# Performance work log

Hardware: AMD Instinct MI355X
Metric: run time of the kernel (lower is better)

## Reference

```python
"""Two consecutive layers of a conditioned hybrid autoregressive decoder trunk.

Layer 0 (even): one combined input projection whose columns are split between a
  GLA head group (gated linear attention, low-rank data-dependent decay, chunked)
  and a FoX head group (forgetting attention with QK-norm, 128-query blocks);
  head outputs are concatenated and passed through one output projection.
Layer 1 (odd): one combined input projection split between an S5 group
  (complex-diagonal MIMO state-space layer, ZOH, associative scan, GELU + GLU)
  and a gMLP spatial-gating group (causal 128x128 position mixing per head group);
  outputs concatenated into one output projection.
Every layer: adaLN-modulated RMSNorm -> mixer -> gated residual, then
  adaLN-modulated RMSNorm -> squared-ReLU MLP -> gated residual.

Inputs:  x (BATCH, SEQ, D_MODEL) float32, c (BATCH, D_MODEL) float32, parameters.
Output:  (BATCH, SEQ, D_MODEL).
"""
import math
import jax
import jax.numpy as jnp
from jax import lax
import numpy as np

D_MODEL = 1024
BATCH = 8
SEQ = 8192
DEPTH = 2

HEAD_DIM = 64
MIX_HALF = D_MODEL // 2
GLA_HEADS = MIX_HALF // HEAD_DIM
FOX_HEADS = MIX_HALF // HEAD_DIM
GLA_RANK = 16
GLA_TAU = 16.0
GLA_CHUNK = 64
FOX_BLOCK = 128
S5_GROUP_WIDTH = 16
S5_GROUPS = MIX_HALF // S5_GROUP_WIDTH
S5_STATE = 64
S5_CHUNK = 128
SGU_GROUPS = 8
SGU_GROUP_WIDTH = MIX_HALF // SGU_GROUPS
SGU_CHUNK = 128
D_FF = 4 * D_MODEL
N_EVEN = (DEPTH + 1) // 2
N_ODD = DEPTH // 2
EPS = 1e-6
EVEN_SIZES = (MIX_HALF, MIX_HALF, MIX_HALF, MIX_HALF, GLA_RANK, MIX_HALF, MIX_HALF, MIX_HALF, FOX_HEADS)
EVEN_SPLITS = tuple(int(v) for v in np.cumsum(EVEN_SIZES)[:-1])
EVEN_WIDTH = int(sum(EVEN_SIZES))
ODD_WIDTH = 3 * MIX_HALF


def _rms(x):
    x = x.astype(jnp.float32)
    return x * lax.rsqrt(jnp.mean(x * x, axis=-1, keepdims=True) + EPS)


def _gla(q, k, v, log_a):
    B, S, H, Dh = q.shape
    n = S // GLA_CHUNK

    def chunks(t):
        return t.astype(jnp.float32).reshape(B, n, GLA_CHUNK, H, Dh).transpose(1, 0, 3, 2, 4)

    q = q.astype(jnp.float32) * (Dh ** -0.5)
    mask = jnp.tril(jnp.ones((GLA_CHUNK, GLA_CHUNK), dtype=bool))

    def step(state, inp):
        qc, kc, vc, lc = inp
        bc = jnp.cumsum(lc, axis=2)
        o_inter = jnp.einsum('bhtk,bhkv->bhtv', qc * jnp.exp(bc), state)
        diff = bc[:, :, :, None, :] - bc[:, :, None, :, :]
        decay = jnp.exp(jnp.where(mask[:, :, None], diff, -jnp.inf))
        scores = jnp.einsum('bhtk,bhtsk,bhsk->bhts', qc, decay, kc)
        o = o_inter + jnp.einsum('bhts,bhsv->bhtv', scores, vc)
        b_last = bc[:, :, -1:, :]
        state = (jnp.exp(b_last[:, :, 0, :])[..., None] * state
                 + jnp.einsum('bhsk,bhsv->bhkv', kc * jnp.exp(b_last - bc), vc))
        return state, o

    state0 = jnp.zeros((B, H, Dh, Dh), jnp.float32)
    _, o = lax.scan(step, state0, (chunks(q), chunks(k), chunks(v), chunks(log_a)))
    return o.transpose(1, 0, 3, 2, 4).reshape(B, S, H, Dh)


def _fox(q, k, v, f_logit, q_gain, k_gain):
    B, S, H, Dh = q.shape
    q = (_rms(q) * q_gain).transpose(0, 2, 1, 3)
    k = (_rms(k) * k_gain).transpose(0, 2, 1, 3)
    v = v.astype(jnp.float32).transpose(0, 2, 1, 3)
    cum = jnp.cumsum(jax.nn.log_sigmoid(f_logit.astype(jnp.float32)), axis=1).transpose(0, 2, 1)
    nb = S // FOX_BLOCK
    qb = q.reshape(B, H, nb, FOX_BLOCK, Dh).transpose(2, 0, 1, 3, 4)
    cb = cum.reshape(B, H, nb, FOX_BLOCK).transpose(2, 0, 1, 3)
    pos = jnp.arange(S, dtype=jnp.int32)
    pb = pos.reshape(nb, FOX_BLOCK)
    scale = Dh ** -0.5

    def block(args):
        qi, ci, pi = args
        logits = (jnp.einsum('bhqd,bhkd->bhqk', qi, k) * scale
                  + ci[..., None] - cum[:, :, None, :])
        logits = jnp.where(pi[:, None] >= pos[None, :], logits, -jnp.inf)
        return jnp.einsum('bhqk,bhkd->bhqd', jax.nn.softmax(logits, axis=-1), v)

    out = lax.map(block, (qb, cb, pb))
    return out.transpose(1, 0, 3, 2, 4).reshape(B, S, H, Dh)


def _ssm_combine(e1, e2):
    a1r, a1i, b1r, b1i = e1
    a2r, a2i, b2r, b2i = e2
    return (a2r * a1r - a2i * a1i,
            a2r * a1i + a2i * a1r,
            a2r * b1r - a2i * b1i + b2r,
            a2r * b1i + a2i * b1r + b2i)


def _s5(u, lam_re, lam_im, log_dt, b_re, b_im, c_re, c_im, d_skip):
    B, S, _ = u.shape
    f32 = jnp.float32
    lam_re, lam_im, b_re, b_im, c_re, c_im, d_skip = (
        t.astype(f32) for t in (lam_re, lam_im, b_re, b_im, c_re, c_im, d_skip))
    dt = jnp.exp(log_dt.astype(f32))[:, None]
    mag = jnp.exp(lam_re * dt)
    ang = lam_im * dt
    abar_re = mag * jnp.cos(ang)
    abar_im = mag * jnp.sin(ang)
    den = lam_re * lam_re + lam_im * lam_im
    coef_re = ((abar_re - 1.0) * lam_re + abar_im * lam_im) / den
    coef_im = (abar_im * lam_re - (abar_re - 1.0) * lam_im) / den
    bbar_re = coef_re[..., None] * b_re - coef_im[..., None] * b_im
    bbar_im = coef_re[..., None] * b_im + coef_im[..., None] * b_re
    n = S // S5_CHUNK
    uc = u.astype(f32).reshape(B, n, S5_CHUNK, S5_GROUPS, S5_GROUP_WIDTH).transpose(1, 0, 2, 3, 4)

    def step(carry, u_chunk):
        x_re0, x_im0 = carry
        bu_re = jnp.einsum('bcgi,gpi->bcgp', u_chunk, bbar_re)
        bu_im = jnp.einsum('bcgi,gpi->bcgp', u_chunk, bbar_im)
        a_re = jnp.broadcast_to(abar_re, bu_re.shape)
        a_im = jnp.broadcast_to(abar_im, bu_re.shape)
        acc_re, acc_im, x_re, x_im = lax.associative_scan(
            _ssm_combine, (a_re, a_im, bu_re, bu_im), axis=1)
        x_re = x_re + acc_re * x_re0[:, None] - acc_im * x_im0[:, None]
        x_im = x_im + acc_re * x_im0[:, None] + acc_im * x_re0[:, None]
        y = (jnp.einsum('bcgp,gip->bcgi', x_re, c_re)
             - jnp.einsum('bcgp,gip->bcgi', x_im, c_im)
             + d_skip * u_chunk)
        return (x_re[:, -1], x_im[:, -1]), y

    zeros = jnp.zeros((B, S5_GROUPS, S5_STATE), f32)
    _, y = lax.scan(step, (zeros, zeros), uc)
    return y.transpose(1, 0, 2, 3, 4).reshape(B, S, MIX_HALF)


def _sgu(z, ln_gain, ln_bias, w_s, b_s):
    B, S, _ = z.shape
    z = jax.nn.gelu(z.astype(jnp.float32))
    u, v = z[..., :MIX_HALF], z[..., MIX_HALF:]
    mu = jnp.mean(v, axis=-1, keepdims=True)
    var = jnp.mean(jnp.square(v - mu), axis=-1, keepdims=True)
    v = (v - mu) * lax.rsqrt(var + EPS) * ln_gain + ln_bias
    n = S // SGU_CHUNK
    v = v.reshape(B, n, SGU_CHUNK, SGU_GROUPS, SGU_GROUP_WIDTH)
    mask = jnp.tril(jnp.ones((SGU_CHUNK, SGU_CHUNK), dtype=bool))
    w = jnp.where(mask[None], w_s.astype(jnp.float32), 0.0)
    mixed = jnp.einsum('gts,bnsgc->bntgc', w, v) + b_s.astype(jnp.float32).T[None, None, :, :, None]
    return u * mixed.reshape(B, S, MIX_HALF)


def _even_mixer(h, w_in, w_out, w_lr, b_lr, gla_gain, b_f, q_gain, k_gain):
    B, S, _ = h.shape
    proj = jnp.einsum('bsd,de->bse', h, w_in)
    gq, gk, gv, gg, glr, fq, fk, fv, ff = jnp.split(proj, EVEN_SPLITS, axis=-1)

    def heads(t):
        return t.reshape(B, S, -1, HEAD_DIM)

    log_a = jax.nn.log_sigmoid((jnp.einsum('bsr,re->bse', glr, w_lr) + b_lr).astype(jnp.float32)) / GLA_TAU
    o_gla = _gla(heads(gq), heads(gk), heads(gv), heads(log_a))
    o_gla = _rms(o_gla) * gla_gain * jax.nn.silu(heads(gg).astype(jnp.float32))
    o_fox = _fox(heads(fq), heads(fk), heads(fv), ff + b_f, q_gain, k_gain)
    mixed = jnp.concatenate([o_gla.reshape(B, S, -1), o_fox.reshape(B, S, -1)], axis=-1)
    return jnp.einsum('bse,ed->bsd', mixed.astype(h.dtype), w_out)


def _odd_mixer(h, w_in, w_out, lam_re, lam_im, log_dt, b_re, b_im, c_re, c_im, d_skip,
               w_glu, b_glu, ln_gain, ln_bias, w_s, b_s):
    proj = jnp.einsum('bsd,de->bse', h, w_in)
    s5_in, sgu_z = proj[..., :MIX_HALF], proj[..., MIX_HALF:]
    y = jax.nn.gelu(_s5(s5_in, lam_re, lam_im, log_dt, b_re, b_im, c_re, c_im, d_skip))
    y = y * jax.nn.sigmoid(jnp.einsum('bse,ef->bsf', y, w_glu.astype(jnp.float32)) + b_glu)
    y_sgu = _sgu(sgu_z, ln_gain, ln_bias, w_s, b_s)
    mixed = jnp.concatenate([y, y_sgu], axis=-1)
    return jnp.einsum('bse,ed->bsd', mixed.astype(h.dtype), w_out)


def setup_inputs(seed: int = 0) -> dict:
    key = jax.random.key(seed)
    ks = jax.random.split(key, 30)
    f32 = jnp.float32

    def nrm(k, shape, scale):
        return jax.random.normal(k, shape, f32) * scale

    n_idx = jnp.arange(S5_STATE, dtype=f32)
    return {
        "x": nrm(ks[0], (BATCH, SEQ, D_MODEL), 1.0),
        "c": nrm(ks[1], (BATCH, D_MODEL), 1.0),
        "ada_w": nrm(ks[2], (DEPTH, D_MODEL, 6 * D_MODEL), D_MODEL ** -0.5),
        "ada_b": nrm(ks[3], (DEPTH, 6 * D_MODEL), 0.01),
        "even_w_in": nrm(ks[4], (N_EVEN, D_MODEL, EVEN_WIDTH), D_MODEL ** -0.5),
        "even_w_out": nrm(ks[5], (N_EVEN, D_MODEL, D_MODEL), D_MODEL ** -0.5),
        "gla_w_lr": nrm(ks[6], (N_EVEN, GLA_RANK, MIX_HALF), GLA_RANK ** -0.5),
        "gla_b_lr": nrm(ks[7], (N_EVEN, MIX_HALF), 0.01),
        "gla_gain": 1.0 + nrm(ks[8], (N_EVEN, GLA_HEADS, HEAD_DIM), 0.01),
        "fox_b_f": nrm(ks[9], (N_EVEN, FOX_HEADS), 0.01),
        "fox_q_gain": 1.0 + nrm(ks[10], (N_EVEN, FOX_HEADS, HEAD_DIM), 0.01),
        "fox_k_gain": 1.0 + nrm(ks[11], (N_EVEN, FOX_HEADS, HEAD_DIM), 0.01),
        "odd_w_in": nrm(ks[12], (N_ODD, D_MODEL, ODD_WIDTH), D_MODEL ** -0.5),
        "odd_w_out": nrm(ks[13], (N_ODD, D_MODEL, D_MODEL), D_MODEL ** -0.5),
        "s5_lam_re": -0.5 + nrm(ks[14], (N_ODD, S5_GROUPS, S5_STATE), 0.01),
        "s5_lam_im": jnp.pi * n_idx + nrm(ks[15], (N_ODD, S5_GROUPS, S5_STATE), 0.01),
        "s5_log_dt": jax.random.uniform(ks[16], (N_ODD, S5_GROUPS), f32,
                                        minval=math.log(1e-3), maxval=math.log(1e-1)),
        "s5_b_re": nrm(ks[17], (N_ODD, S5_GROUPS, S5_STATE, S5_GROUP_WIDTH), (2 * S5_GROUP_WIDTH) ** -0.5),
        "s5_b_im": nrm(ks[18], (N_ODD, S5_GROUPS, S5_STATE, S5_GROUP_WIDTH), (2 * S5_GROUP_WIDTH) ** -0.5),
        "s5_c_re": nrm(ks[19], (N_ODD, S5_GROUPS, S5_GROUP_WIDTH, S5_STATE), (2 * S5_STATE) ** -0.5),
        "s5_c_im": nrm(ks[20], (N_ODD, S5_GROUPS, S5_GROUP_WIDTH, S5_STATE), (2 * S5_STATE) ** -0.5),
        "s5_d": nrm(ks[21], (N_ODD, S5_GROUPS, S5_GROUP_WIDTH), 1.0),
        "s5_w_glu": nrm(ks[22], (N_ODD, MIX_HALF, MIX_HALF), MIX_HALF ** -0.5),
        "s5_b_glu": nrm(ks[23], (N_ODD, MIX_HALF), 0.01),
        "sgu_ln_gain": 1.0 + nrm(ks[24], (N_ODD, MIX_HALF), 0.01),
        "sgu_ln_bias": nrm(ks[25], (N_ODD, MIX_HALF), 0.01),
        "sgu_w_s": nrm(ks[26], (N_ODD, SGU_GROUPS, SGU_CHUNK, SGU_CHUNK), SGU_CHUNK ** -0.5),
        "sgu_b_s": 1.0 + nrm(ks[27], (N_ODD, SGU_GROUPS, SGU_CHUNK), 0.01),
        "mlp_w1": nrm(ks[28], (DEPTH, D_MODEL, D_FF), D_MODEL ** -0.5),
        "mlp_w2": nrm(ks[29], (DEPTH, D_FF, D_MODEL), D_FF ** -0.5),
    }


def reference(x, c, ada_w, ada_b, even_w_in, even_w_out, gla_w_lr, gla_b_lr, gla_gain,
              fox_b_f, fox_q_gain, fox_k_gain, odd_w_in, odd_w_out, s5_lam_re, s5_lam_im,
              s5_log_dt, s5_b_re, s5_b_im, s5_c_re, s5_c_im, s5_d, s5_w_glu, s5_b_glu,
              sgu_ln_gain, sgu_ln_bias, sgu_w_s, sgu_b_s, mlp_w1, mlp_w2):
    c_act = jax.nn.silu(c)
    for layer in range(DEPTH):
        mod = jnp.einsum('bd,de->be', c_act, ada_w[layer]) + ada_b[layer]
        sh1, sc1, g1, sh2, sc2, g2 = jnp.split(mod.astype(jnp.float32), 6, axis=-1)
        h = (_rms(x) * (1.0 + sc1[:, None]) + sh1[:, None]).astype(x.dtype)
        i = layer // 2
        if layer % 2 == 0:
            y = _even_mixer(h, even_w_in[i], even_w_out[i], gla_w_lr[i], gla_b_lr[i], gla_gain[i],
                            fox_b_f[i], fox_q_gain[i], fox_k_gain[i])
        else:
            y = _odd_mixer(h, odd_w_in[i], odd_w_out[i], s5_lam_re[i], s5_lam_im[i], s5_log_dt[i],
                           s5_b_re[i], s5_b_im[i], s5_c_re[i], s5_c_im[i], s5_d[i], s5_w_glu[i],
                           s5_b_glu[i], sgu_ln_gain[i], sgu_ln_bias[i], sgu_w_s[i], sgu_b_s[i])
        x = x + (g1[:, None] * y).astype(x.dtype)
        h = (_rms(x) * (1.0 + sc2[:, None]) + sh2[:, None]).astype(x.dtype)
        hid = jnp.square(jax.nn.relu(jnp.einsum('bsd,df->bsf', h, mlp_w1[layer])))
        x = x + (g2[:, None] * jnp.einsum('bsf,fd->bsd', hid, mlp_w2[layer])).astype(x.dtype)
    return x
```

## Files before the change

### kernel.hip

```cpp
#include <hip/hip_runtime.h>
#include <hip/hip_cooperative_groups.h>
#include <cstdio>
namespace cg = cooperative_groups;

#define LAS __attribute__((address_space(3)))
#define GAS __attribute__((address_space(1)))
typedef unsigned short bf16_t;
typedef short bf16x8 __attribute__((ext_vector_type(8)));
typedef short bf16x4 __attribute__((ext_vector_type(4)));
typedef float f32x4 __attribute__((ext_vector_type(4)));
typedef float f32x2 __attribute__((ext_vector_type(2)));
typedef unsigned u32x4 __attribute__((ext_vector_type(4)));
typedef unsigned u32x2 __attribute__((ext_vector_type(2)));

constexpr int T = 65536, SEQ = 8192, D = 1024, FFD = 4096;
constexpr int LD0 = 3840, LD1 = 1536;
constexpr int C_GQ = 0, C_GK = 512, C_GV = 1024, C_GG = 1536, C_FQ = 2048, C_FK = 2560, C_FV = 3072, C_LR = 3584, C_FF = 3600;
constexpr float EPS = 1e-6f;
constexpr size_t MiB = 1u << 20;
constexpr size_t WS_CTL = 0, WS_WIN0 = 2 * MiB, WS_WOUT0 = 10 * MiB, WS_W1_0 = 12 * MiB, WS_W2_0 = 20 * MiB, WS_WIN1 = 28 * MiB, WS_WOUT1 = 31 * MiB,
                 WS_WGLU = 33 * MiB, WS_W1_1 = 34 * MiB, WS_W2_1 = 42 * MiB, WS_WSB = 50 * MiB, WS_MOD = 51 * MiB, WS_S5P = 52 * MiB, WS_CUM = 53 * MiB,
                 WS_H = 64 * MiB, WS_MIX = 192 * MiB, WS_BIG = 320 * MiB, WS_WB0 = 832 * MiB, WS_WB1 = 896 * MiB, WS_WB2 = 920 * MiB, WS_END = 984 * MiB;
constexpr size_t WS_PRM = 56 * MiB, WS_ROWSS = 57 * MiB  , WS_SHW = 61 * MiB  , WS_YS5 = WS_BIG + 256 * MiB;
constexpr int PR_WLR = 0, PR_BLR = 8192, PR_GGAIN = 8704, PR_BF = 9216, PR_QG = 9280, PR_KG = 9792, PR_S5D = 10304, PR_BGLU = 10816, PR_LNG = 11328, PR_LNB = 11840, PR_BS = 12352;
constexpr size_t S5_ABAR = 0, S5_BB = 16384, S5_CM = 16384 + 131072;
constexpr int LDS_BYTES = 147456;
constexpr int NT = 512;

struct Args { const float* in[30]; float* out; unsigned char* ws; };

typedef __bf16 bf16x2_t __attribute__((ext_vector_type(2)));
__device__ __forceinline__ unsigned pkbf(float lo, float hi) { f32x2 v = {lo, hi}; bf16x2_t b = __builtin_convertvector(v, bf16x2_t); return __builtin_bit_cast(unsigned, b); }
__device__ __forceinline__ float bflo(unsigned w) { return __uint_as_float(w << 16); }
__device__ __forceinline__ float bfhi(unsigned w) { return __uint_as_float(w & 0xffff0000u); }
__device__ __forceinline__ void unpack8(u32x4 w, float* f) { f[0] = bflo(w.x); f[1] = bfhi(w.x); f[2] = bflo(w.y); f[3] = bfhi(w.y); f[4] = bflo(w.z); f[5] = bfhi(w.z); f[6] = bflo(w.w); f[7] = bfhi(w.w); }
__device__ __forceinline__ float sigmoidf_(float x) { return 1.0f / (1.0f + __expf(-x)); }
__device__ __forceinline__ float siluf_(float x) { return x * sigmoidf_(x); }
__device__ __forceinline__ float gelu_tanh(float x) { const float u = 1.5957691216057308f * (x + 0.044715f * x * x * x); return x * sigmoidf_(u); }
__device__ __forceinline__ float logsig(float x) { return fminf(x, 0.f) - __logf(1.0f + __expf(-fabsf(x))); }
__device__ __forceinline__ int otid() { int t = threadIdx.x; asm volatile("" : "+v"(t)); return t; }
#define LDS_WAIT() asm volatile("s_waitcnt lgkmcnt(0)" ::: "memory")
#define BAR_LDS() do { asm volatile("s_waitcnt lgkmcnt(0)" ::: "memory"); __builtin_amdgcn_s_barrier(); asm volatile("" ::: "memory"); } while (0)
#define MFMA16(a, b, c) __builtin_amdgcn_mfma_f32_16x16x32_bf16((a), (b), (c), 0, 0, 0)
__device__ __forceinline__ bf16x8 as_bf16x8(u32x4 v) { return __builtin_bit_cast(bf16x8, v); }

namespace pg8 {
constexpr int BM = 256, BK = 64, HALF = 128, HTB = HALF * BK * 2, STAGE_BYTES = 8 * HTB, NXCD = 8, WGM = 8;
__device__ __forceinline__ int lds_byte(int r, int c) { const int st = (r >> 4) * 2 + (c >> 5), rr = r & 15, cc = c & 31, ob = rr * 64 + cc * 2; return st * 1024 + (ob ^ (((ob >> 9) & 1) << 5)); }
__device__ __forceinline__ void stage_rc(int b, int& R, int& C) { const int st = b / 1024, sb = b % 1024, swz = sb ^ (((sb >> 9) & 1) << 5); R = (st >> 1) * 16 + swz / 64; C = (st & 1) * 32 + (swz % 64) / 2; }
__device__ __forceinline__ int perm32(int rho) { const int n = rho >> 4, i = rho & 15; return 8 * (i >> 2) + 4 * n + (i & 3); }
struct Unit { int pm, pn; };
struct Gemm { const bf16_t* A; const bf16_t* Bt; int M, N, K; size_t bbatch; };
struct StaticOrder {
    int nM, nN, nwg, G, c;
    __device__ void init(int M, int N, int G_, int c_) { nM = M / BM; nN = N / BM; nwg = nM * nN; G = G_; c = c_; }
    __device__ bool next(int i, Unit& u) const {
        const long L = (long)i * G + c; if (L >= nwg) return false;
        int wgid = (int)L; { const int q = nwg / NXCD, r = nwg % NXCD, xcd = wgid % NXCD, off = wgid / NXCD; wgid = (xcd < r ? xcd * (q + 1) : r * (q + 1) + (xcd - r) * q) + off; }
        const int nig = WGM * nN, gid = wgid / nig, fm = gid * WGM, gsz = (nM - fm) < WGM ? (nM - fm) : WGM;
        u.pm = fm + ((wgid % nig) % gsz); u.pn = (wgid % nig) / gsz; return true;
    }
};

struct Epi {
    int mode, sub; GAS bf16_t* O; int ldc; const GAS float* base32; GAS float* out32; const GAS float* gate; const GAS bf16_t* Y; const GAS float* bias; GAS float* rowss; const GAS float* shw; int ldsh;
    __device__ __forceinline__ void operator()(const f32x4 (&acc)[2][2][4][2], const Unit& u, int wr, int wc, int fr, int fq) const {
        const int row0 = u.pm * BM + wr * 64 + fr, col0 = u.pn * BM + wc * 32 + 8 * fq, bidx = (u.pm * BM) >> 13;
        if (mode >= 6) {
            const GAS float* gp = gate + (size_t)bidx * 6144 + col0;
            f32x4 gg[2][2];
#pragma unroll
            for (int bj = 0; bj < 2; ++bj) { gg[bj][0] = *(const GAS f32x4*)(gp + bj * HALF); gg[bj][1] = *(const GAS f32x4*)(gp + bj * HALF + 4); }
            if (mode == 6) {
#pragma unroll
                for (int ai = 0; ai < 2; ++ai)
#pragma unroll
                    for (int mh = 0; mh < 2; ++mh) { f32x4 bb[2][2][2];
#pragma unroll
                        for (int ml = 0; ml < 2; ++ml) { const size_t off = (size_t)(row0 + ai * HALF + (2 * mh + ml) * 16) * D + col0;
#pragma unroll
                            for (int bj = 0; bj < 2; ++bj) { bb[ml][bj][0] = *(const GAS f32x4*)(base32 + off + bj * HALF); bb[ml][bj][1] = *(const GAS f32x4*)(base32 + off + bj * HALF + 4); } }
#pragma unroll
                        for (int ml = 0; ml < 2; ++ml) { const int m = 2 * mh + ml; const size_t row = (size_t)(row0 + ai * HALF + m * 16), off = row * D + col0; float ss = 0.f;
#pragma unroll
                            for (int bj = 0; bj < 2; ++bj) { const f32x4 x0 = bb[ml][bj][0] + gg[bj][0] * acc[ai][bj][m][0], x1 = bb[ml][bj][1] + gg[bj][1] * acc[ai][bj][m][1];
                                ss += (x0[0] * x0[0] + x0[1] * x0[1]) + (x0[2] * x0[2] + x0[3] * x0[3]) + (x1[0] * x1[0] + x1[1] * x1[1]) + (x1[2] * x1[2] + x1[3] * x1[3]);
                                u32x4 w; w.x = pkbf(x0[0], x0[1]); w.y = pkbf(x0[2], x0[3]); w.z = pkbf(x1[0], x1[1]); w.w = pkbf(x1[2], x1[3]); *(GAS u32x4*)(O + off + bj * HALF) = w; }
                            ss += __shfl_xor(ss, 16); ss += __shfl_xor(ss, 32); if (fq == 0) rowss[row * 16 + u.pn * 4 + wc] = ss; }
                        asm volatile("" ::: "memory"); }
            } else {
#pragma unroll
                for (int ai = 0; ai < 2; ++ai) { u32x4 bw[4][2];
#pragma unroll
                    for (int m = 0; m < 4; ++m) { const size_t off = (size_t)(row0 + ai * HALF + m * 16) * D + col0;
#pragma unroll
                        for (int bj = 0; bj < 2; ++bj) bw[m][bj] = *(const GAS u32x4*)(O + off + bj * HALF); }
#pragma unroll
                    for (int m = 0; m < 4; ++m) { const size_t row = (size_t)(row0 + ai * HALF + m * 16), off = row * D + col0; float ss = 0.f;
#pragma unroll
                        for (int bj = 0; bj < 2; ++bj) { const u32x4 t = bw[m][bj];
                            const f32x4 b0 = (f32x4){bflo(t.x), bfhi(t.x), bflo(t.y), bfhi(t.y)}, b1 = (f32x4){bflo(t.z), bfhi(t.z), bflo(t.w), bfhi(t.w)};
                            const f32x4 x0 = b0 + gg[bj][0] * acc[ai][bj][m][0], x1 = b1 + gg[bj][1] * acc[ai][bj][m][1];
                            if (mode == 8) { *(GAS f32x4*)(out32 + off + bj * HALF) = x0; *(GAS f32x4*)(out32 + off + bj * HALF + 4) = x1; }
                            else { ss += (x0[0] * x0[0] + x0[1] * x0[1]) + (x0[2] * x0[2] + x0[3] * x0[3]) + (x1[0] * x1[0] + x1[1] * x1[1]) + (x1[2] * x1[2] + x1[3] * x1[3]);
                                u32x4 w; w.x = pkbf(x0[0], x0[1]); w.y = pkbf(x0[2], x0[3]); w.z = pkbf(x1[0], x1[1]); w.w = pkbf(x1[2], x1[3]); *(GAS u32x4*)(O + off + bj * HALF) = w; } }
                        if (mode != 8) { ss += __shfl_xor(ss, 16); ss += __shfl_xor(ss, 32); if (fq == 0) rowss[row * 16 + u.pn * 4 + wc] = ss; } }
                    asm volatile("" ::: "memory"); }
            }
        } else if (mode == 3) {
#pragma unroll
            for (int bj = 0; bj < 2; ++bj) {
                const f32x4 b0 = *(const GAS f32x4*)(bias + col0 + bj * HALF), b1 = *(const GAS f32x4*)(bias + col0 + bj * HALF + 4);
#pragma unroll
                for (int ai = 0; ai < 2; ++ai)
#pragma unroll
                    for (int m = 0; m < 4; ++m) { const size_t row = (size_t)(row0 + ai * HALF + m * 16);
                        const u32x4 yw = *(const GAS u32x4*)(Y + row * 512 + col0 + bj * HALF); float y[8]; unpack8(yw, y);
                        const f32x4 v0 = acc[ai][bj][m][0] + b0, v1 = acc[ai][bj][m][1] + b1; float o[8];
#pragma unroll
                        for (int j = 0; j < 4; ++j) { o[j] = y[j] * sigmoidf_(v0[j]); o[4 + j] = y[4 + j] * sigmoidf_(v1[j]); }
                        u32x4 w; w.x = pkbf(o[0], o[1]); w.y = pkbf(o[2], o[3]); w.z = pkbf(o[4], o[5]); w.w = pkbf(o[6], o[7]);
                        *(GAS u32x4*)(O + row * D + col0 + bj * HALF) = w; asm volatile("" ::: "memory"); } }
        } else {
            const bool act2 = (sub == 2) && (u.pn >= 2);
            float rr[8]; f32x4 sb[2][2];
#pragma unroll
            for (int j = 0; j < 8; ++j) rr[j] = 1.0f;
#pragma unroll
            for (int bj = 0; bj < 2; ++bj) { sb[bj][0] = (f32x4){0.f, 0.f, 0.f, 0.f}; sb[bj][1] = sb[bj][0]; }
            if (mode == 5) {
                const int lane = fq * 16 + fr; float slot[2];
                f32x4 pp[2][4];
#pragma unroll
                for (int h = 0; h < 2; ++h) { const int li = lane + 64 * h, am = li >> 4; const size_t row = (size_t)(u.pm * BM + (am >> 2) * HALF + wr * 64 + (am & 3) * 16 + (li & 15));
                    const GAS f32x4* rp = (const GAS f32x4*)(rowss + row * 16);
#pragma unroll
                    for (int k = 0; k < 4; ++k) pp[h][k] = rp[k]; }
                const GAS float* sp = shw + (size_t)bidx * ldsh + col0;
#pragma unroll
                for (int bj = 0; bj < 2; ++bj) { sb[bj][0] = *(const GAS f32x4*)(sp + bj * HALF); sb[bj][1] = *(const GAS f32x4*)(sp + bj * HALF + 4); }
#pragma unroll
                for (int h = 0; h < 2; ++h) { const f32x4 s = (pp[h][0] + pp[h][1]) + (pp[h][2] + pp[h][3]); slot[h] = rsqrtf(((s[0] + s[1]) + (s[2] + s[3])) * (1.0f / D) + EPS); }
#pragma unroll
                for (int j = 0; j < 8; ++j) rr[j] = __shfl(slot[j >> 2], (j & 3) * 16 + fr);
            }
#pragma unroll
            for (int ai = 0; ai < 2; ++ai)
#pragma unroll
                for (int m = 0; m < 4; ++m) { const size_t row = (size_t)(row0 + ai * HALF + m * 16); GAS bf16_t* rowp = O + row * ldc + col0; const float r = rr[ai * 4 + m];
#pragma unroll
                    for (int bj = 0; bj < 2; ++bj) { f32x4 v0 = acc[ai][bj][m][0], v1 = acc[ai][bj][m][1];
                        if (mode == 5) { v0 = v0 * r + sb[bj][0]; v1 = v1 * r + sb[bj][1]; }
                        if (sub == 1) {
#pragma unroll
                            for (int j = 0; j < 4; ++j) { const float a0 = fmaxf(v0[j], 0.f), a1 = fmaxf(v1[j], 0.f); v0[j] = a0 * a0; v1[j] = a1 * a1; } }
                        if (act2) {
#pragma unroll
                            for (int j = 0; j < 4; ++j) { v0[j] = gelu_tanh(v0[j]); v1[j] = gelu_tanh(v1[j]); } }
                        u32x4 w; w.x = pkbf(v0[0], v0[1]); w.y = pkbf(v0[2], v0[3]); w.z = pkbf(v1[0], v1[1]); w.w = pkbf(v1[2], v1[3]);
                        *(GAS u32x4*)(rowp + bj * HALF) = w; }
                    asm volatile("" ::: "memory"); }
        }
    }
};

__device__ __forceinline__ void gemm_phase(LAS unsigned char* lds, const Gemm g, const StaticOrder& S, const Epi& E) {

    const int tid = otid(), wid = __builtin_amdgcn_readfirstlane(tid >> 6), lane = tid & 63, wr = wid >> 2, wc = wid & 3, fr = lane & 15, fq = lane >> 4;
    const int K = g.K, nt = K / BK;
    unsigned voffA[2], voffB[2];
#pragma unroll
    for (int i = 0; i < 2; ++i) { int R, C; stage_rc(tid * 16 + i * 8192, R, C); const int Rb = (R & ~31) + perm32(R & 31);
        voffA[i] = (unsigned)(R * K + C) * 2u; voffB[i] = (unsigned)(Rb * K + C) * 2u; }
    const size_t kstep = (size_t)(BK * 2);
    const size_t hstep = (size_t)HALF * K * 2;
    const size_t tstep = 2 * hstep;
    const unsigned ldsw = (unsigned)wid * 1024u;
    const int aoff = lds_byte(wr * 64 + fr, fq * 8), boff = lds_byte(wc * 32 + fr, fq * 8);
#define PG8_SA(b, h) (((b) * 2 + (h)) * HTB)
#define PG8_SB(b, h) ((4 + (b) * 2 + (h)) * HTB)
#define PG8_STAGE(bufoff, gbase, voff) do { _Pragma("unroll") for (int _i = 0; _i < 2; ++_i) \
        __builtin_amdgcn_global_load_lds((const unsigned*)((const char*)(gbase) + (voff)[_i]), (LAS unsigned*)(lds + (bufoff) + ldsw + _i * 8192), 16, 0, 0); } while (0)
#define PG8_LDA(dst, b, h) do { _Pragma("unroll") for (int m = 0; m < 4; ++m) _Pragma("unroll") for (int k = 0; k < 2; ++k) dst[m][k] = *(const LAS bf16x8*)(lds + PG8_SA(b, h) + aoff + m * 2048 + k * 1024); } while (0)
#define PG8_LDB(dst, b, h) do { _Pragma("unroll") for (int n = 0; n < 2; ++n) _Pragma("unroll") for (int k = 0; k < 2; ++k) dst[n][k] = *(const LAS bf16x8*)(lds + PG8_SB(b, h) + boff + n * 2048 + k * 1024); } while (0)
#define PG8_MMA(ai, bj, At, Bt) do { __builtin_amdgcn_s_setprio(1); _Pragma("unroll") for (int m = 0; m < 4; ++m) _Pragma("unroll") for (int n = 0; n < 2; ++n) _Pragma("unroll") for (int k = 0; k < 2; ++k) \
        acc[ai][bj][m][n] = __builtin_amdgcn_mfma_f32_16x16x32_bf16(Bt[n][k], At[m][k], acc[ai][bj][m][n], 0, 0, 0); __builtin_amdgcn_s_setprio(0); } while (0)
#define PG8_WAIT_V(n) asm volatile("s_waitcnt vmcnt(" #n ")" ::: "memory")
#define PG8_WAIT_L(n) asm volatile("s_waitcnt lgkmcnt(" #n ")" ::: "memory")
#define PG8_BAR __builtin_amdgcn_s_barrier()
#define PG8_SCHED __builtin_amdgcn_sched_barrier(0)
    Unit cur, nxt; int ui = 0;
    if (!S.next(0, cur)) return;
    f32x4 acc[2][2][4][2];
#pragma unroll
    for (int a = 0; a < 2; ++a)
#pragma unroll
        for (int b = 0; b < 2; ++b)
#pragma unroll
            for (int m = 0; m < 4; ++m)
#pragma unroll
                for (int n = 0; n < 2; ++n) acc[a][b][m][n] = (f32x4){0.f, 0.f, 0.f, 0.f};
    bf16x8 At[4][2], B0[2][2], B1[2][2];
    const char* cA = (const char*)g.A + (size_t)cur.pm * tstep; const char* cB = (const char*)g.Bt + (size_t)cur.pn * tstep + (size_t)(cur.pm >> 5) * g.bbatch;
    PG8_STAGE(PG8_SB(0, 0), cB, voffB); PG8_STAGE(PG8_SA(0, 0), cA, voffA); PG8_STAGE(PG8_SB(0, 1), cB + hstep, voffB); PG8_STAGE(PG8_SA(0, 1), cA + hstep, voffA);
    if (wr == 1) PG8_BAR;
    PG8_WAIT_V(4); PG8_BAR;
    PG8_STAGE(PG8_SB(1, 0), cB + kstep, voffB); PG8_STAGE(PG8_SA(1, 0), cA + kstep, voffA); PG8_STAGE(PG8_SB(1, 1), cB + hstep + kstep, voffB);
    PG8_WAIT_V(6); PG8_BAR;
    for (;;) {
        const bool has_next = S.next(ui + 1, nxt);
        const char* nA = has_next ? (const char*)g.A + (size_t)nxt.pm * tstep : cA; const char* nB = has_next ? (const char*)g.Bt + (size_t)nxt.pn * tstep + (size_t)(nxt.pm >> 5) * g.bbatch : cB;
        for (int t = 0; t < nt; t += 2) {
            const bool last = (t == nt - 2);
            const char* a1 = cA + (size_t)(t + 1) * kstep;
            const char* a2 = last ? nA : cA + (size_t)(t + 2) * kstep; const char* b2 = last ? nB : cB + (size_t)(t + 2) * kstep;
            const char* a3 = a2 + kstep; const char* b3 = b2 + kstep;
            PG8_LDB(B0, 0, 0); PG8_SCHED; PG8_LDA(At, 0, 0); PG8_STAGE(PG8_SA(1, 1), a1 + hstep, voffA);
            PG8_WAIT_L(8); PG8_BAR; PG8_WAIT_L(0); PG8_MMA(0, 0, At, B0); PG8_BAR; PG8_SCHED;
            PG8_LDB(B1, 0, 1); PG8_STAGE(PG8_SB(0, 0), b2, voffB);
            PG8_BAR; PG8_WAIT_L(0); PG8_MMA(0, 1, At, B1); PG8_BAR;
            PG8_LDA(At, 0, 1); PG8_STAGE(PG8_SA(0, 0), a2, voffA);
            PG8_BAR; PG8_WAIT_L(0); PG8_MMA(1, 0, At, B0); PG8_BAR; PG8_SCHED;
            PG8_STAGE(PG8_SB(0, 1), b2 + hstep, voffB);
            PG8_WAIT_V(6); PG8_BAR; PG8_MMA(1, 1, At, B1); PG8_BAR;
            PG8_LDB(B0, 1, 0); PG8_SCHED; PG8_LDA(At, 1, 0); PG8_STAGE(PG8_SA(0, 1), a2 + hstep, voffA);
            PG8_WAIT_L(8); PG8_BAR; PG8_WAIT_L(0); PG8_MMA(0, 0, At, B0); PG8_BAR; PG8_SCHED;
            PG8_LDB(B1, 1, 1); PG8_STAGE(PG8_SB(1, 0), b3, voffB);
            PG8_BAR; PG8_WAIT_L(0); PG8_MMA(0, 1, At, B1); PG8_BAR;
            PG8_LDA(At, 1, 1); PG8_STAGE(PG8_SA(1, 0), a3, voffA);
            PG8_BAR; PG8_WAIT_L(0); PG8_MMA(1, 0, At, B0); PG8_BAR; PG8_SCHED;
            PG8_STAGE(PG8_SB(1, 1), b3 + hstep, voffB);
            PG8_WAIT_V(6); PG8_BAR; PG8_MMA(1, 1, At, B1); PG8_BAR;
        }
        E(acc, cur, wr, wc, fr, fq);
        if (!has_next) break;
#pragma unroll
        for (int a = 0; a < 2; ++a)
#pragma unroll
            for (int b = 0; b < 2; ++b)
#pragma unroll
                for (int m = 0; m < 4; ++m)
#pragma unroll
                    for (int n = 0; n < 2; ++n) acc[a][b][m][n] = (f32x4){0.f, 0.f, 0.f, 0.f};
        cur = nxt; cA = nA; cB = nB; ++ui;
    }
    PG8_WAIT_V(0);
    if (wr == 0) PG8_BAR;
    PG8_BAR;
#undef PG8_SA
#undef PG8_SB
#undef PG8_STAGE
#undef PG8_LDA
#undef PG8_LDB
#undef PG8_MMA
#undef PG8_WAIT_V
#undef PG8_WAIT_L
#undef PG8_BAR
#undef PG8_SCHED
}

}

__device__ __forceinline__ void tr_item(const float* W, int ldw, int ncol0, int K, int nblk, bf16_t* WT, int row_off, LAS float* scr, int item, int lane) {
    const int kb = item / nblk, nb = item % nblk, k0 = 64 * kb, n0 = 32 * nb;
#pragma unroll 8
    for (int i = 0; i < 32; ++i) { const int kk = 2 * i + (lane >> 5); scr[kk * 33 + (lane & 31)] = W[(size_t)(k0 + kk) * ldw + ncol0 + n0 + (lane & 31)]; }
    LDS_WAIT();
    const int c = lane & 7;
#pragma unroll
    for (int j = 0; j < 4; ++j) { const int n = (lane >> 3) + 8 * j; const LAS float* s = scr + (8 * c) * 33 + n;
        u32x4 o; o.x = pkbf(s[0 * 33], s[1 * 33]); o.y = pkbf(s[2 * 33], s[3 * 33]); o.z = pkbf(s[4 * 33], s[5 * 33]); o.w = pkbf(s[6 * 33], s[7 * 33]);
        *(u32x4*)(WT + (size_t)(row_off + n0 + n) * K + k0 + 8 * c) = o; }
    LDS_WAIT();
}

__device__ __forceinline__ void p0_prologue(const Args& a, LAS unsigned char* lds) {
    const int tid = otid(), lane = tid & 63, wave = __builtin_amdgcn_readfirstlane(tid >> 6);
    unsigned char* ws = a.ws;
    if (blockIdx.x < 192) {
        LAS float* cact = (LAS float*)lds;
        LAS float* red = (LAS float*)(lds + 32768);
        const float* c = a.in[1];
        for (int i = tid; i < 8192; i += NT) cact[i] = siluf_(c[i]);
        __syncthreads();
        const int item = blockIdx.x, layer = item / 96, e = 64 * (item % 96) + lane;
        const float* wp = a.in[2] + (size_t)layer * D * 6144 + e;
        float acc[8];
#pragma unroll
        for (int b = 0; b < 8; ++b) acc[b] = 0.f;
        for (int k0 = wave * 128; k0 < wave * 128 + 128; k0 += 8) {
            float wv[8];
#pragma unroll
            for (int i = 0; i < 8; ++i) wv[i] = wp[(size_t)(k0 + i) * 6144];
#pragma unroll
            for (int i = 0; i < 8; ++i)
#pragma unroll
                for (int b = 0; b < 8; ++b) acc[b] += cact[b * 1024 + k0 + i] * wv[i];
        }
#pragma unroll
        for (int b = 0; b < 8; ++b) red[(wave * 8 + b) * 64 + lane] = acc[b];
        __syncthreads();
        { const int b = tid >> 6; float s = 0.f;
#pragma unroll
          for (int w = 0; w < 8; ++w) s += red[(w * 8 + b) * 64 + lane];
          ((float*)(ws + WS_MOD))[(size_t)(layer * 8 + b) * 6144 + e] = s + a.in[3][layer * 6144 + e]; }
        __syncthreads();
    }
    {
        LAS float* scr = (LAS float*)(lds + wave * 16384);
        const int gw = blockIdx.x * 8 + wave, NGW = gridDim.x * 8;
        constexpr int I0 = 16 * 64, I1 = 16 * 48, I2 = 16 * 32, I3 = 16 * 128, I4 = 64 * 32, I5 = 16 * 48, I6 = 16 * 32, I7 = 8 * 16, I8 = I3, I9 = I4;
        constexpr int NIT = I0 + I1 + I2 + I3 + I4 + I5 + I6 + I7 + I8 + I9;
        for (int it = gw; it < NIT; it += NGW) {
            int r = it;
            if (r < I0) { tr_item(a.in[4], 3608, 0, 1024, 64, (bf16_t*)(ws + WS_WIN0), 0, scr, r, lane); continue; } r -= I0;
            if (r < I1) { tr_item(a.in[4], 3608, 2064, 1024, 48, (bf16_t*)(ws + WS_WIN0), 2048, scr, r, lane); continue; } r -= I1;
            if (r < I2) { tr_item(a.in[5], 1024, 0, 1024, 32, (bf16_t*)(ws + WS_WOUT0), 0, scr, r, lane); continue; } r -= I2;
            if (r < I3) { tr_item(a.in[28], 4096, 0, 1024, 128, (bf16_t*)(ws + WS_W1_0), 0, scr, r, lane); continue; } r -= I3;
            if (r < I4) { tr_item(a.in[29], 1024, 0, 4096, 32, (bf16_t*)(ws + WS_W2_0), 0, scr, r, lane); continue; } r -= I4;
            if (r < I5) { tr_item(a.in[12], 1536, 0, 1024, 48, (bf16_t*)(ws + WS_WIN1), 0, scr, r, lane); continue; } r -= I5;
            if (r < I6) { tr_item(a.in[13], 1024, 0, 1024, 32, (bf16_t*)(ws + WS_WOUT1), 0, scr, r, lane); continue; } r -= I6;
            if (r < I7) { tr_item(a.in[22], 512, 0, 512, 16, (bf16_t*)(ws + WS_WGLU), 0, scr, r, lane); continue; } r -= I7;
            if (r < I8) { tr_item(a.in[28] + (size_t)D * FFD, 4096, 0, 1024, 128, (bf16_t*)(ws + WS_W1_1), 0, scr, r, lane); continue; } r -= I8;
            tr_item(a.in[29] + (size_t)D * FFD, 1024, 0, 4096, 32, (bf16_t*)(ws + WS_W2_1), 0, scr, r, lane);
        }
    }
    {
        if (blockIdx.x == 0 && tid == 0) { unsigned* ctl = (unsigned*)(ws + WS_CTL); __hip_atomic_store(ctl, 0u, __ATOMIC_RELAXED, __HIP_MEMORY_SCOPE_AGENT); __hip_atomic_store(ctl + 64, 0u, __ATOMIC_RELAXED, __HIP_MEMORY_SCOPE_AGENT); }
        const int gt = blockIdx.x * NT + tid, NGT = gridDim.x * NT;
        bf16_t* win0 = (bf16_t*)(ws + WS_WIN0);
        for (int i = gt; i < 256 * 1024; i += NGT) { const int n = i >> 10, k = i & 1023; float v = 0.f;
            if (n < 16) v = a.in[4][(size_t)k * 3608 + 2048 + n]; else if (n < 24) v = a.in[4][(size_t)k * 3608 + 3600 + (n - 16)];
            win0[(size_t)(3584 + n) * 1024 + k] = (bf16_t)(pkbf(v, 0.f) & 0xffffu); }
        bf16_t* wsb = (bf16_t*)(ws + WS_WSB);
        for (int i = gt; i < 8 * 128 * 128; i += NGT) { const int t = (i >> 7) & 127, s = i & 127; const float v = (s <= t) ? a.in[26][i] : 0.f; wsb[i] = (bf16_t)(pkbf(v, 0.f) & 0xffffu); }
        { float* prm = (float*)(ws + WS_PRM);
          for (int i = gt; i < 8192; i += NGT) prm[PR_WLR + i] = a.in[6][i];
          for (int i = gt; i < 1024; i += NGT) prm[PR_BS + i] = a.in[27][i];
          for (int i = gt; i < 512; i += NGT) { prm[PR_BLR + i] = a.in[7][i]; prm[PR_GGAIN + i] = a.in[8][i]; prm[PR_QG + i] = a.in[10][i]; prm[PR_KG + i] = a.in[11][i]; prm[PR_S5D + i] = a.in[21][i];
              prm[PR_BGLU + i] = a.in[23][i]; prm[PR_LNG + i] = a.in[24][i]; prm[PR_LNB + i] = a.in[25][i]; }
          for (int i = gt; i < 8; i += NGT) prm[PR_BF + i] = a.in[9][i]; }
        float* abar = (float*)(ws + WS_S5P + S5_ABAR); bf16_t* Bb = (bf16_t*)(ws + WS_S5P + S5_BB); bf16_t* Cm = (bf16_t*)(ws + WS_S5P + S5_CM);
        for (int i = gt; i < 32 * 64; i += NGT) { const int g = i >> 6, p = i & 63;
            const float lr = a.in[14][i], li = a.in[15][i], dt = expf(a.in[16][g]);
            const float mag = expf(lr * dt), ang = li * dt, ar = mag * cosf(ang), ai = mag * sinf(ang), den = lr * lr + li * li;
            const float cr = ((ar - 1.0f) * lr + ai * li) / den, ci = (ai * lr - (ar - 1.0f) * li) / den;
            abar[2 * i] = ar; abar[2 * i + 1] = ai;
            for (int k = 0; k < 16; ++k) { const float br = a.in[17][(size_t)i * 16 + k], bi = a.in[18][(size_t)i * 16 + k];
                Bb[((size_t)g * 128 + p) * 16 + k] = (bf16_t)(pkbf(cr * br - ci * bi, 0.f) & 0xffffu);
                Bb[((size_t)g * 128 + 64 + p) * 16 + k] = (bf16_t)(pkbf(cr * bi + ci * br, 0.f) & 0xffffu); } }
        for (int i = gt; i < 32 * 16 * 64; i += NGT) { const int gi = i >> 6, p = i & 63;
            Cm[(size_t)gi * 128 + p] = (bf16_t)(pkbf(a.in[19][i], 0.f) & 0xffffu); Cm[(size_t)gi * 128 + 64 + p] = (bf16_t)(pkbf(-a.in[20][i], 0.f) & 0xffffu); }
    }
}

__device__ __forceinline__ void norm_phase(const float* x, const float* mod, int off_sh, int off_sc, bf16_t* H) {
    const int tid_ = otid(); const int lane = tid_ & 63, gw = blockIdx.x * 8 + (tid_ >> 6), NGW = gridDim.x * 8;
    for (int m = gw; m < T; m += NGW) {
        const GAS f32x4* xr = (const GAS f32x4*)(x + (size_t)m * D) + lane;
        const GAS float* mp = (const GAS float*)mod + (size_t)(m >> 13) * 6144;
        f32x4 v[4]; float s = 0.f;
#pragma unroll
        for (int j = 0; j < 4; ++j) { v[j] = xr[64 * j]; s += (v[j].x * v[j].x + v[j].y * v[j].y) + (v[j].z * v[j].z + v[j].w * v[j].w); }
#pragma unroll
        for (int o = 1; o < 64; o <<= 1) s += __shfl_xor(s, o);
        const float r = rsqrtf(s * (1.0f / D) + EPS);
        GAS u32x2* o8 = (GAS u32x2*)(H + (size_t)m * D) + lane;
#pragma unroll
        for (int j = 0; j < 4; ++j) { const f32x4 sc = *((const GAS f32x4*)(mp + off_sc) + lane + 64 * j), sh = *((const GAS f32x4*)(mp + off_sh) + lane + 64 * j);
            const f32x4 y = v[j] * r * (sc + 1.0f) + sh; u32x2 w; w.x = pkbf(y.x, y.y); w.y = pkbf(y.z, y.w); o8[64 * j] = w; }
    }
}

__device__ __forceinline__ void prep_phase(unsigned char* ws, LAS unsigned char* lds) {
    const int tid = otid(), lane = tid & 63, wave = tid >> 6;
    const GAS float* mod = (const GAS float*)(ws + WS_MOD);
    LAS float* sc = (LAS float*)lds; LAS float* sh = (LAS float*)(lds + 32768);
    for (int site = 0; site < 3; ++site) {
        const int N = (site == 1) ? LD1 : FFD, layer = site ? 1 : 0, osc = (site == 1) ? 1024 : 4096, osh = (site == 1) ? 0 : 3072;
        const GAS bf16_t* Wt = (const GAS bf16_t*)(ws + (site == 0 ? WS_W1_0 : site == 1 ? WS_WIN1 : WS_W1_1));
        GAS bf16_t* WB = (GAS bf16_t*)(ws + (site == 0 ? WS_WB0 : site == 1 ? WS_WB1 : WS_WB2));
        GAS float* shw = (GAS float*)(ws + WS_SHW) + (size_t)site * 8 * 4096;
        __syncthreads();
        for (int i = tid; i < 8192; i += NT) { const int b = i >> 10, k = i & 1023; const GAS float* mp = mod + (size_t)(layer * 8 + b) * 6144; sc[i] = 1.0f + mp[osc + k]; sh[i] = mp[osh + k]; }
        __syncthreads();
        for (int n = blockIdx.x * 8 + wave; n < N; n += gridDim.x * 8) {
            const u32x4 w0 = *(const GAS u32x4*)(Wt + (size_t)n * D + 16 * lane), w1 = *(const GAS u32x4*)(Wt + (size_t)n * D + 16 * lane + 8);
            float wv[16]; unpack8(w0, wv); unpack8(w1, wv + 8);
#pragma unroll 1
            for (int b = 0; b < 8; ++b) { float o[16]; float dot = 0.f;
#pragma unroll
                for (int i4 = 0; i4 < 4; ++i4) { const f32x4 s4 = *(const LAS f32x4*)(sc + b * 1024 + 16 * lane + 4 * i4), h4 = *(const LAS f32x4*)(sh + b * 1024 + 16 * lane + 4 * i4);
#pragma unroll
                    for (int j = 0; j < 4; ++j) { o[4 * i4 + j] = wv[4 * i4 + j] * s4[j]; dot += wv[4 * i4 + j] * h4[j]; } }
                u32x4 p0, p1; p0.x = pkbf(o[0], o[1]); p0.y = pkbf(o[2], o[3]); p0.z = pkbf(o[4], o[5]); p0.w = pkbf(o[6], o[7]); p1.x = pkbf(o[8], o[9]); p1.y = pkbf(o[10], o[11]); p1.z = pkbf(o[12], o[13]); p1.w = pkbf(o[14], o[15]);
                GAS bf16_t* dst = WB + ((size_t)b * N + n) * D + 16 * lane; *(GAS u32x4*)dst = p0; *(GAS u32x4*)(dst + 8) = p1;
#pragma unroll
                for (int o2 = 1; o2 < 64; o2 <<= 1) dot += __shfl_xor(dot, o2);
                if (lane == 0) shw[(size_t)b * N + n] = dot; }
        }
    }
}

__device__ __forceinline__ void cum_phase(unsigned char* ws, LAS unsigned char* lds) {
    if (blockIdx.x >= 8) return;
    const int b = blockIdx.x, tid = otid(), lane = tid & 63, wave = tid >> 6;
    const bf16_t* P0 = (const bf16_t*)(ws + WS_BIG); float* cum = (float*)(ws + WS_CUM);
    LAS float* wt = (LAS float*)lds;
    float bf[8];
#pragma unroll
    for (int h = 0; h < 8; ++h) bf[h] = ((const float*)(ws + WS_PRM))[PR_BF + h];
    float run[8];
#pragma unroll
    for (int h = 0; h < 8; ++h) run[h] = 0.f;
    const size_t m0 = (size_t)b * SEQ + 16 * tid;
    for (int i = 0; i < 16; ++i) { const u32x4 w = *(const u32x4*)(P0 + (m0 + i) * LD0 + C_FF); float f[8]; unpack8(w, f);
#pragma unroll
        for (int h = 0; h < 8; ++h) run[h] += logsig(f[h] + bf[h]); }
    float incl[8];
#pragma unroll
    for (int h = 0; h < 8; ++h) { float v = run[h];
#pragma unroll
        for (int d = 1; d < 64; d <<= 1) { const float o = __shfl_up(v, d); if (lane >= d) v += o; }
        incl[h] = v; }
    if (lane == 63) {
#pragma unroll
        for (int h = 0; h < 8; ++h) wt[wave * 8 + h] = incl[h]; }
    __syncthreads();
    float off[8];
#pragma unroll
    for (int h = 0; h < 8; ++h) { float o = incl[h] - run[h]; for (int w = 0; w < wave; ++w) o += wt[w * 8 + h]; off[h] = o; }
    for (int i = 0; i < 16; ++i) { const u32x4 w = *(const u32x4*)(P0 + (m0 + i) * LD0 + C_FF); float f[8]; unpack8(w, f);
#pragma unroll
        for (int h = 0; h < 8; ++h) { off[h] += logsig(f[h] + bf[h]); cum[(size_t)(b * 8 + h) * SEQ + 16 * tid + i] = off[h]; } }
}

__device__ __forceinline__ int q_next(unsigned* ctr, LAS int* slot) {
    __syncthreads();
    if (threadIdx.x == 0) *slot = (int)atomicAdd(ctr, 1u);
    __syncthreads();
    return *slot;
}

__device__ __forceinline__ void gla_item(unsigned char* ws, LAS unsigned char* lds, int b, int h) {
    const int tid = otid(), lane = tid & 63, w = __builtin_amdgcn_readfirstlane(tid >> 6), c = lane & 15, q = lane >> 4;
    const GAS bf16_t* P0 = (const GAS bf16_t*)(ws + WS_BIG); GAS bf16_t* MIX = (GAS bf16_t*)(ws + WS_MIX); const GAS float* prm = (const GAS float*)(ws + WS_PRM);
    LAS bf16_t* Qp = (LAS bf16_t*)(lds); LAS bf16_t* Kp = (LAS bf16_t*)(lds + 9216); LAS bf16_t* Kt = (LAS bf16_t*)(lds + 18432); LAS bf16_t* Vt = (LAS bf16_t*)(lds + 27648);
    LAS bf16_t* Pm = (LAS bf16_t*)(lds + 36864); LAS bf16_t* St = (LAS bf16_t*)(lds + 46080); LAS float* dec = (LAS float*)(lds + 55296);
    LAS float* wl = (LAS float*)(lds + 55552); LAS float* blr = (LAS float*)(lds + 59648);
    for (int i = tid; i < 2304; i += NT) ((LAS unsigned*)St)[i] = 0u;
    for (int i = tid; i < 1024; i += NT) wl[i] = prm[PR_WLR + (i >> 6) * 512 + 64 * h + (i & 63)];
    if (tid < 64) blr[tid] = prm[PR_BLR + 64 * h + tid];
    float gain[16];
#pragma unroll
    for (int vi = 0; vi < 4; ++vi)
#pragma unroll
        for (int j = 0; j < 4; ++j) gain[vi * 4 + j] = prm[PR_GGAIN + h * 64 + 16 * vi + 4 * q + j];
    f32x4 sacc[4];
#pragma unroll
    for (int vi = 0; vi < 4; ++vi) sacc[vi] = (f32x4){0.f, 0.f, 0.f, 0.f};
    const size_t rowbase = (size_t)b * SEQ;
    u32x4 rq, rk, rv, rl0, rl1;
    { const GAS bf16_t* p = P0 + (rowbase + lane) * LD0; rq = *(const GAS u32x4*)(p + C_GQ + 64 * h + 8 * w); rk = *(const GAS u32x4*)(p + C_GK + 64 * h + 8 * w); rv = *(const GAS u32x4*)(p + C_GV + 64 * h + 8 * w);
      rl0 = *(const GAS u32x4*)(p + C_LR); rl1 = *(const GAS u32x4*)(p + C_LR + 8); }
    __syncthreads();
    for (int ch = 0; ch < 128; ++ch) {
        {
            float glr[16]; unpack8(rl0, glr); unpack8(rl1, glr + 8);
            f32x4 z0 = *(const LAS f32x4*)(blr + 8 * w), z1 = *(const LAS f32x4*)(blr + 8 * w + 4);
#pragma unroll
            for (int r = 0; r < 16; ++r) { const f32x4 w0 = *(const LAS f32x4*)(wl + r * 64 + 8 * w), w1 = *(const LAS f32x4*)(wl + r * 64 + 8 * w + 4); z0 += w0 * glr[r]; z1 += w1 * glr[r]; }
            float bc[8];
#pragma unroll
            for (int j = 0; j < 4; ++j) { bc[j] = logsig(z0[j]) * 0.0625f; bc[4 + j] = logsig(z1[j]) * 0.0625f; }
#pragma unroll
            for (int d = 1; d < 64; d <<= 1) {
#pragma unroll
                for (int j = 0; j < 8; ++j) { const float o = __shfl_up(bc[j], d); if (lane >= d) bc[j] += o; } }
            float qf[8], kf[8]; unpack8(rq, qf); unpack8(rk, kf);
            float qp[8], kp[8], kpp[8], bl[8];
#pragma unroll
            for (int j = 0; j < 8; ++j) { bl[j] = __shfl(bc[j], 63); qp[j] = qf[j] * 0.125f * __expf(bc[j]); kp[j] = kf[j] * __expf(-bc[j]); kpp[j] = kf[j] * __expf(bl[j] - bc[j]); }
            u32x4 wq, wk; wq.x = pkbf(qp[0], qp[1]); wq.y = pkbf(qp[2], qp[3]); wq.z = pkbf(qp[4], qp[5]); wq.w = pkbf(qp[6], qp[7]);
            wk.x = pkbf(kp[0], kp[1]); wk.y = pkbf(kp[2], kp[3]); wk.z = pkbf(kp[4], kp[5]); wk.w = pkbf(kp[6], kp[7]);
            *(LAS u32x4*)(Qp + lane * 72 + 8 * w) = wq; *(LAS u32x4*)(Kp + lane * 72 + 8 * w) = wk;
            const unsigned vv[4] = {rv.x, rv.y, rv.z, rv.w};
#pragma unroll
            for (int j = 0; j < 8; ++j) { Kt[(8 * w + j) * 72 + lane] = (bf16_t)(pkbf(kpp[j], 0.f) & 0xffffu); Vt[(8 * w + j) * 72 + lane] = (bf16_t)((j & 1) ? (vv[j >> 1] >> 16) : (vv[j >> 1] & 0xffffu)); }
            if (lane == 63) {
#pragma unroll
                for (int j = 0; j < 8; ++j) dec[8 * w + j] = __expf(bl[j]); }
        }
        if (ch + 1 < 128) { const GAS bf16_t* p = P0 + (rowbase + 64 * (ch + 1) + lane) * LD0; rq = *(const GAS u32x4*)(p + C_GQ + 64 * h + 8 * w); rk = *(const GAS u32x4*)(p + C_GK + 64 * h + 8 * w); rv = *(const GAS u32x4*)(p + C_GV + 64 * h + 8 * w);
            rl0 = *(const GAS u32x4*)(p + C_LR); rl1 = *(const GAS u32x4*)(p + C_LR + 8); }
        BAR_LDS();
        f32x4 oacc[4];
        {
            const int ti = w & 3;
            const bf16x8 qf0 = *(const LAS bf16x8*)(Qp + (16 * ti + c) * 72 + 8 * q), qf1 = *(const LAS bf16x8*)(Qp + (16 * ti + c) * 72 + 8 * q + 32);
#pragma unroll
            for (int u = 0; u < 2; ++u) { const int si = 2 * (w >> 2) + u; f32x4 acc = (f32x4){0.f, 0.f, 0.f, 0.f};
                if (si <= ti) { const bf16x8 k0 = *(const LAS bf16x8*)(Kp + (16 * si + c) * 72 + 8 * q), k1 = *(const LAS bf16x8*)(Kp + (16 * si + c) * 72 + 8 * q + 32);
                    acc = MFMA16(k0, qf0, acc); acc = MFMA16(k1, qf1, acc);
#pragma unroll
                    for (int j = 0; j < 4; ++j) if (16 * si + 4 * q + j > 16 * ti + c) acc[j] = 0.f; }
                u32x2 pw; pw.x = pkbf(acc[0], acc[1]); pw.y = pkbf(acc[2], acc[3]);
                *(LAS u32x2*)(Pm + (16 * ti + c) * 72 + 16 * si + 4 * q) = pw; }
            if (w < 4) {
#pragma unroll
                for (int vi = 0; vi < 4; ++vi) { const bf16x8 s0 = *(const LAS bf16x8*)(St + (16 * vi + c) * 72 + 8 * q), s1 = *(const LAS bf16x8*)(St + (16 * vi + c) * 72 + 8 * q + 32);
                    f32x4 acc = (f32x4){0.f, 0.f, 0.f, 0.f}; acc = MFMA16(s0, qf0, acc); acc = MFMA16(s1, qf1, acc); oacc[vi] = acc; } }
        }
        BAR_LDS();
        if (w < 4) {
            const bf16x8 p0 = *(const LAS bf16x8*)(Pm + (16 * w + c) * 72 + 8 * q), p1 = *(const LAS bf16x8*)(Pm + (16 * w + c) * 72 + 8 * q + 32);
            float ssq = 0.f;
#pragma unroll
            for (int vi = 0; vi < 4; ++vi) { const bf16x8 v0 = *(const LAS bf16x8*)(Vt + (16 * vi + c) * 72 + 8 * q), v1 = *(const LAS bf16x8*)(Vt + (16 * vi + c) * 72 + 8 * q + 32);
                oacc[vi] = MFMA16(v0, p0, oacc[vi]); oacc[vi] = MFMA16(v1, p1, oacc[vi]);
#pragma unroll
                for (int j = 0; j < 4; ++j) ssq += oacc[vi][j] * oacc[vi][j]; }
            ssq += __shfl_xor(ssq, 16); ssq += __shfl_xor(ssq, 32);
            const float r = rsqrtf(ssq * (1.0f / 64.0f) + EPS);
            const size_t m = rowbase + 64 * ch + 16 * w + c;
#pragma unroll
            for (int vi = 0; vi < 4; ++vi) { const u32x2 gw = *(const GAS u32x2*)(P0 + m * LD0 + C_GG + 64 * h + 16 * vi + 4 * q);
                const float g0 = bflo(gw.x), g1 = bfhi(gw.x), g2 = bflo(gw.y), g3 = bfhi(gw.y);
                u32x2 ow; ow.x = pkbf(oacc[vi][0] * r * gain[vi * 4 + 0] * siluf_(g0), oacc[vi][1] * r * gain[vi * 4 + 1] * siluf_(g1));
                ow.y = pkbf(oacc[vi][2] * r * gain[vi * 4 + 2] * siluf_(g2), oacc[vi][3] * r * gain[vi * 4 + 3] * siluf_(g3));
                *(GAS u32x2*)(MIX + m * D + 64 * h + 16 * vi + 4 * q) = ow; }
        } else {
            const int ki = w - 4;
            const f32x4 d4 = *(const LAS f32x4*)(dec + 16 * ki + 4 * q);
            const bf16x8 k0 = *(const LAS bf16x8*)(Kt + (16 * ki + c) * 72 + 8 * q), k1 = *(const LAS bf16x8*)(Kt + (16 * ki + c) * 72 + 8 * q + 32);
#pragma unroll
            for (int vi = 0; vi < 4; ++vi) { const bf16x8 v0 = *(const LAS bf16x8*)(Vt + (16 * vi + c) * 72 + 8 * q), v1 = *(const LAS bf16x8*)(Vt + (16 * vi + c) * 72 + 8 * q + 32);
                f32x4 s = sacc[vi] * d4; s = MFMA16(k0, v0, s); s = MFMA16(k1, v1, s); sacc[vi] = s;
                u32x2 sw; sw.x = pkbf(s[0], s[1]); sw.y = pkbf(s[2], s[3]);
                *(LAS u32x2*)(St + (16 * vi + c) * 72 + 16 * ki + 4 * q) = sw; }
        }
        BAR_LDS();
    }
}

__device__ __forceinline__ void fox_item(unsigned char* ws, LAS unsigned char* lds, int b, int h, int qi) {
    const int tid = otid(), lane = tid & 63, w = __builtin_amdgcn_readfirstlane(tid >> 6), c = lane & 15, q = lane >> 4;
    const GAS bf16_t* P0 = (const GAS bf16_t*)(ws + WS_BIG); GAS bf16_t* MIX = (GAS bf16_t*)(ws + WS_MIX);
    const GAS float* cumb = (const GAS float*)(ws + WS_CUM) + (size_t)(b * 8 + h) * SEQ;
    LAS bf16_t* Kn = (LAS bf16_t*)(lds); LAS bf16_t* Vt = (LAS bf16_t*)(lds + 9216); LAS float* cumk = (LAS float*)(lds + 18432);
    const GAS float* gq = (const GAS float*)(ws + WS_PRM) + PR_QG + h * 64; const GAS float* gk = (const GAS float*)(ws + WS_PRM) + PR_KG + h * 64;
    float mq = fabsf(gq[lane]), mk = fabsf(gk[lane]);
#pragma unroll
    for (int o = 1; o < 64; o <<= 1) { mq = fmaxf(mq, __shfl_xor(mq, o)); mk = fmaxf(mk, __shfl_xor(mk, o)); }
    const float B2 = 16.0f * mq * mk * 1.001f;
    const int t0 = 128 * qi, t = t0 + 16 * w + c; const size_t rowbase = (size_t)b * SEQ, m = rowbase + t;
    const float cum_t0 = cumb[t0], cum_t = cumb[t];
    bf16x8 qf[2];
    { const u32x4 r0 = *(const GAS u32x4*)(P0 + m * LD0 + C_FQ + 64 * h + 8 * q), r1 = *(const GAS u32x4*)(P0 + m * LD0 + C_FQ + 64 * h + 8 * q + 32);
      float f[16]; unpack8(r0, f); unpack8(r1, f + 8); float ss = 0.f;
#pragma unroll
      for (int e = 0; e < 16; ++e) ss += f[e] * f[e];
      ss += __shfl_xor(ss, 16); ss += __shfl_xor(ss, 32);
      const float r = rsqrtf(ss * (1.0f / 64.0f) + EPS) * 0.125f;
#pragma unroll
      for (int kk = 0; kk < 2; ++kk) { float g[8];
#pragma unroll
          for (int e = 0; e < 8; ++e) g[e] = f[8 * kk + e] * r * gq[8 * q + 32 * kk + e];
          u32x4 pw; pw.x = pkbf(g[0], g[1]); pw.y = pkbf(g[2], g[3]); pw.z = pkbf(g[4], g[5]); pw.w = pkbf(g[6], g[7]); qf[kk] = as_bf16x8(pw); } }
    f32x4 oacc[4];
#pragma unroll
    for (int di = 0; di < 4; ++di) oacc[di] = (f32x4){0.f, 0.f, 0.f, 0.f};
    float mrun = -1e30f, lpart = 0.f;
    const int srow = tid >> 3, dc = tid & 7;
    float gkr[8];
#pragma unroll
    for (int e = 0; e < 8; ++e) gkr[e] = gk[8 * dc + e];
    int j = 2 * qi + 1;
    u32x4 rk, rv; float rc;
    { const size_t ms = rowbase + 64 * j + srow; rk = *(const GAS u32x4*)(P0 + ms * LD0 + C_FK + 64 * h + 8 * dc); rv = *(const GAS u32x4*)(P0 + ms * LD0 + C_FV + 64 * h + 8 * dc); rc = cumb[64 * j + srow]; }
    for (;;) {
        { float f[8]; unpack8(rk, f); float ss = 0.f;
#pragma unroll
          for (int e = 0; e < 8; ++e) ss += f[e] * f[e];
          ss += __shfl_xor(ss, 1); ss += __shfl_xor(ss, 2); ss += __shfl_xor(ss, 4);
          const float r = rsqrtf(ss * (1.0f / 64.0f) + EPS);
#pragma unroll
          for (int e = 0; e < 8; ++e) f[e] = f[e] * r * gkr[e];
          u32x4 pw; pw.x = pkbf(f[0], f[1]); pw.y = pkbf(f[2], f[3]); pw.z = pkbf(f[4], f[5]); pw.w = pkbf(f[6], f[7]);
          *(LAS u32x4*)(Kn + srow * 72 + 8 * dc) = pw;
          const unsigned vv[4] = {rv.x, rv.y, rv.z, rv.w};
#pragma unroll
          for (int e = 0; e < 8; ++e) Vt[(8 * dc + e) * 72 + srow] = (bf16_t)((e & 1) ? (vv[e >> 1] >> 16) : (vv[e >> 1] & 0xffffu));
          if (dc == 0) cumk[srow] = rc; }
        const int jn = j - 1;
        bool cont = jn >= 0;
        if (cont && jn < 2 * qi) cont = (B2 + cum_t0 - cumb[64 * jn + 63]) >= -110.0f;
        if (cont) { const size_t ms = rowbase + 64 * jn + srow; rk = *(const GAS u32x4*)(P0 + ms * LD0 + C_FK + 64 * h + 8 * dc); rv = *(const GAS u32x4*)(P0 + ms * LD0 + C_FV + 64 * h + 8 * dc); rc = cumb[64 * jn + srow]; }
        BAR_LDS();
        if (!(j == 2 * qi + 1 && w < 4)) {
            float sv[4][4]; float mx = -1e30f;
#pragma unroll
            for (int si = 0; si < 4; ++si) { f32x4 acc = (f32x4){0.f, 0.f, 0.f, 0.f};
                const bf16x8 k0 = *(const LAS bf16x8*)(Kn + (16 * si + c) * 72 + 8 * q), k1 = *(const LAS bf16x8*)(Kn + (16 * si + c) * 72 + 8 * q + 32);
                acc = MFMA16(k0, qf[0], acc); acc = MFMA16(k1, qf[1], acc);
                const f32x4 ck = *(const LAS f32x4*)(cumk + 16 * si + 4 * q);
#pragma unroll
                for (int jj = 0; jj < 4; ++jj) { float lg = acc[jj] + (cum_t - ck[jj]); if (j >= 2 * qi && (64 * j + 16 * si + 4 * q + jj) > t) lg = -1e30f; sv[si][jj] = lg; mx = fmaxf(mx, lg); } }
            mx = fmaxf(mx, __shfl_xor(mx, 16)); mx = fmaxf(mx, __shfl_xor(mx, 32));
            const float mnew = fmaxf(mrun, mx), alpha = __expf(mrun - mnew); mrun = mnew;
            float ps = 0.f;
#pragma unroll
            for (int si = 0; si < 4; ++si)
#pragma unroll
                for (int jj = 0; jj < 4; ++jj) { sv[si][jj] = __expf(sv[si][jj] - mnew); ps += sv[si][jj]; }
            lpart = lpart * alpha + ps;
#pragma unroll
            for (int di = 0; di < 4; ++di) oacc[di] *= alpha;
#pragma unroll
            for (int kk = 0; kk < 2; ++kk) { u32x4 pw; pw.x = pkbf(sv[2 * kk][0], sv[2 * kk][1]); pw.y = pkbf(sv[2 * kk][2], sv[2 * kk][3]); pw.z = pkbf(sv[2 * kk + 1][0], sv[2 * kk + 1][1]); pw.w = pkbf(sv[2 * kk + 1][2], sv[2 * kk + 1][3]);
                const bf16x8 pf = as_bf16x8(pw);
#pragma unroll
                for (int di = 0; di < 4; ++di) { const u32x2 va = *(const LAS u32x2*)(Vt + (16 * di + c) * 72 + 32 * kk + 4 * q), vb = *(const LAS u32x2*)(Vt + (16 * di + c) * 72 + 32 * kk + 16 + 4 * q);
                    u32x4 vw; vw.x = va.x; vw.y = va.y; vw.z = vb.x; vw.w = vb.y; oacc[di] = MFMA16(as_bf16x8(vw), pf, oacc[di]); } }
        }
        BAR_LDS();
        if (!cont) break;
        j = jn;
    }
    float l = lpart; l += __shfl_xor(l, 16); l += __shfl_xor(l, 32);
    const float inv = 1.0f / l;
#pragma unroll
    for (int di = 0; di < 4; ++di) { u32x2 ow; ow.x = pkbf(oacc[di][0] * inv, oacc[di][1] * inv); ow.y = pkbf(oacc[di][2] * inv, oacc[di][3] * inv);
        *(GAS u32x2*)(MIX + m * D + 512 + 64 * h + 16 * di + 4 * q) = ow; }
}

__device__ __forceinline__ void s5_item(unsigned char* ws, LAS unsigned char* lds, int b, int g) {
    const int tid = otid(), lane = tid & 63, w = __builtin_amdgcn_readfirstlane(tid >> 6), c = lane & 15, q = lane >> 4;
    const GAS bf16_t* P1 = (const GAS bf16_t*)(ws + WS_BIG); GAS bf16_t* YS = (GAS bf16_t*)(ws + WS_YS5);
    const GAS float* abar = (const GAS float*)(ws + WS_S5P + S5_ABAR); const GAS bf16_t* Bb = (const GAS bf16_t*)(ws + WS_S5P + S5_BB); const GAS bf16_t* Cm = (const GAS bf16_t*)(ws + WS_S5P + S5_CM);
    LAS float* bu = (LAS float*)(lds + w * 12800); LAS bf16_t* xs = (LAS bf16_t*)(lds + w * 12800 + 8448); LAS float* E = (LAS float*)(lds + 102400);
    const float ar = abar[(g * 64 + lane) * 2], ai = abar[(g * 64 + lane) * 2 + 1];
    float pr = ar, pi = ai;
#pragma unroll
    for (int i = 0; i < 10; ++i) { const float nr = pr * pr - pi * pi, ni = 2.0f * pr * pi; pr = nr; pi = ni; }
    bf16x8 bfr[8], cfr[4];
    const bf16x8 zero8 = (bf16x8){0, 0, 0, 0, 0, 0, 0, 0};
#pragma unroll
    for (int pt = 0; pt < 8; ++pt) bfr[pt] = (q < 2) ? *(const GAS bf16x8*)(Bb + ((size_t)(g * 128 + 16 * pt + c)) * 16 + 8 * q) : zero8;
#pragma unroll
    for (int kk = 0; kk < 4; ++kk) cfr[kk] = *(const GAS bf16x8*)(Cm + (size_t)(g * 16 + c) * 128 + 32 * kk + 8 * q);
    float dsk[4];
#pragma unroll
    for (int j = 0; j < 4; ++j) dsk[j] = ((const GAS float*)(ws + WS_PRM))[PR_S5D + g * 16 + 4 * q + j];
    float xr = 0.f, xi = 0.f;
    for (int pass = 0; pass < 2; ++pass) {
        const size_t mbase = (size_t)b * SEQ + 1024 * w + c;
        bf16x8 uf_n = (q < 2) ? *(const GAS bf16x8*)(P1 + mbase * LD1 + 16 * g + 8 * q) : zero8;
        u32x2 uw_n = *(const GAS u32x2*)(P1 + mbase * LD1 + 16 * g + 4 * q);
        for (int sc = 0; sc < 64; ++sc) {
            const size_t m = mbase + 16 * sc;
            const bf16x8 uf = uf_n; const u32x2 uw = uw_n;
            if (sc + 1 < 64) { const size_t mn = m + 16;
                uf_n = (q < 2) ? *(const GAS bf16x8*)(P1 + mn * LD1 + 16 * g + 8 * q) : zero8; uw_n = *(const GAS u32x2*)(P1 + mn * LD1 + 16 * g + 4 * q); }
#pragma unroll
            for (int pt = 0; pt < 8; ++pt) { f32x4 acc = (f32x4){0.f, 0.f, 0.f, 0.f}; acc = MFMA16(bfr[pt], uf, acc); *(LAS f32x4*)(bu + c * 132 + 16 * pt + 4 * q) = acc; }
            LDS_WAIT();
#pragma unroll
            for (int tt = 0; tt < 16; ++tt) { const float br = bu[tt * 132 + lane], bi = bu[tt * 132 + 64 + lane];
                const float nr = ar * xr - ai * xi + br, ni = ar * xi + ai * xr + bi; xr = nr; xi = ni;
                if (pass) { xs[tt * 136 + lane] = (bf16_t)(pkbf(xr, 0.f) & 0xffffu); xs[tt * 136 + 64 + lane] = (bf16_t)(pkbf(xi, 0.f) & 0xffffu); } }
            if (pass) {
                LDS_WAIT();
                f32x4 acc = (f32x4){0.f, 0.f, 0.f, 0.f};
#pragma unroll
                for (int kk = 0; kk < 4; ++kk) { const bf16x8 xf = *(const LAS bf16x8*)(xs + c * 136 + 32 * kk + 8 * q); acc = MFMA16(cfr[kk], xf, acc); }
                const float y0 = gelu_tanh(acc[0] + dsk[0] * bflo(uw.x)), y1 = gelu_tanh(acc[1] + dsk[1] * bfhi(uw.x)), y2 = gelu_tanh(acc[2] + dsk[2] * bflo(uw.y)), y3 = gelu_tanh(acc[3] + dsk[3] * bfhi(uw.y));
                u32x2 ow; ow.x = pkbf(y0, y1); ow.y = pkbf(y2, y3);
                *(GAS u32x2*)(YS + m * 512 + 16 * g + 4 * q) = ow;
            }
            LDS_WAIT();
        }
        if (pass == 0) {
            E[w * 128 + lane] = xr; E[w * 128 + 64 + lane] = xi;
            __syncthreads();
            float cr = 0.f, ci = 0.f;
            for (int w2 = 0; w2 < w; ++w2) { const float er = E[w2 * 128 + lane], ei = E[w2 * 128 + 64 + lane]; const float nr = pr * cr - pi * ci + er, ni = pr * ci + pi * cr + ei; cr = nr; ci = ni; }
            xr = cr; xi = ci;
        }
    }
}

__device__ __forceinline__ void sgu_item(unsigned char* ws, LAS unsigned char* lds, int b, int n) {
    const int tid = otid(), lane = tid & 63, w = __builtin_amdgcn_readfirstlane(tid >> 6), c = lane & 15, q = lane >> 4;
    const GAS bf16_t* P1 = (const GAS bf16_t*)(ws + WS_BIG); GAS bf16_t* MIX = (GAS bf16_t*)(ws + WS_MIX); const GAS bf16_t* wsb = (const GAS bf16_t*)(ws + WS_WSB);
    LAS bf16_t* Vt = (LAS bf16_t*)lds;
    const size_t m0 = (size_t)b * SEQ + 128 * n;
    {
        const int s = tid >> 2, qq = tid & 3; const GAS bf16_t* vp = P1 + (m0 + s) * LD1 + 1024 + 128 * qq;
        u32x4 rv[16]; float sum = 0.f, ssq = 0.f;
#pragma unroll
        for (int i = 0; i < 16; ++i) { rv[i] = *(const GAS u32x4*)(vp + 8 * i); float f[8]; unpack8(rv[i], f);
#pragma unroll
            for (int e = 0; e < 8; ++e) { sum += f[e]; ssq += f[e] * f[e]; } }
        sum += __shfl_xor(sum, 1); sum += __shfl_xor(sum, 2); ssq += __shfl_xor(ssq, 1); ssq += __shfl_xor(ssq, 2);
        const float mu = sum * (1.0f / 512.0f), var = fmaxf(ssq * (1.0f / 512.0f) - mu * mu, 0.f), rstd = rsqrtf(var + EPS);
        const GAS float* lg = (const GAS float*)(ws + WS_PRM) + PR_LNG + 128 * qq; const GAS float* lb = (const GAS float*)(ws + WS_PRM) + PR_LNB + 128 * qq;
#pragma unroll
        for (int i = 0; i < 16; ++i) { float f[8]; unpack8(rv[i], f);
            const f32x4 g0 = *(const GAS f32x4*)(lg + 8 * i), g1 = *(const GAS f32x4*)(lg + 8 * i + 4), b0 = *(const GAS f32x4*)(lb + 8 * i), b1 = *(const GAS f32x4*)(lb + 8 * i + 4);
#pragma unroll
            for (int e = 0; e < 8; ++e) { const float gg = e < 4 ? g0[e & 3] : g1[e & 3], bb = e < 4 ? b0[e & 3] : b1[e & 3]; const float y = (f[e] - mu) * rstd * gg + bb;
                Vt[(128 * qq + 8 * i + e) * 136 + s] = (bf16_t)(pkbf(y, 0.f) & 0xffffu); } }
    }
    __syncthreads();
    const int nk = (w >> 1) + 1; const int trow = 16 * w + c; const size_t m = m0 + trow;
    for (int g = 0; g < 8; ++g) {
        f32x4 acc[4];
#pragma unroll
        for (int ct = 0; ct < 4; ++ct) acc[ct] = (f32x4){0.f, 0.f, 0.f, 0.f};
        for (int kk = 0; kk < nk; ++kk) { const bf16x8 wf = *(const GAS bf16x8*)(wsb + ((size_t)g * 128 + trow) * 128 + 32 * kk + 8 * q);
#pragma unroll
            for (int ct = 0; ct < 4; ++ct) { const bf16x8 vf = *(const LAS bf16x8*)(Vt + (64 * g + 16 * ct + c) * 136 + 32 * kk + 8 * q); acc[ct] = MFMA16(vf, wf, acc[ct]); } }
        const float bs = ((const GAS float*)(ws + WS_PRM))[PR_BS + g * 128 + trow];
#pragma unroll
        for (int ct = 0; ct < 4; ++ct) { const u32x2 uw = *(const GAS u32x2*)(P1 + m * LD1 + 512 + 64 * g + 16 * ct + 4 * q);
            u32x2 ow; ow.x = pkbf(bflo(uw.x) * (acc[ct][0] + bs), bfhi(uw.x) * (acc[ct][1] + bs)); ow.y = pkbf(bflo(uw.y) * (acc[ct][2] + bs), bfhi(uw.y) * (acc[ct][3] + bs));
            *(GAS u32x2*)(MIX + m * D + 512 + 64 * g + 16 * ct + 4 * q) = ow; }
    }
}

__device__ __forceinline__ void grid_bar(unsigned* bar, unsigned k) {
    asm volatile("s_waitcnt vmcnt(0) lgkmcnt(0)" ::: "memory");
    __syncthreads();
    if (threadIdx.x == 0) {
        const unsigned target = (k + 1u) * gridDim.x;
        __builtin_amdgcn_fence(__ATOMIC_RELEASE, "agent"); asm volatile("s_waitcnt vmcnt(0)" ::: "memory");
        __hip_atomic_fetch_add(bar, 1u, __ATOMIC_RELAXED, __HIP_MEMORY_SCOPE_AGENT);
        while (__hip_atomic_load(bar, __ATOMIC_RELAXED, __HIP_MEMORY_SCOPE_AGENT) < target) __builtin_amdgcn_s_sleep(1);
        __builtin_amdgcn_fence(__ATOMIC_ACQUIRE, "agent"); asm volatile("s_waitcnt vmcnt(0)" ::: "memory");
    }
    __syncthreads();
}
#define GSYNC(k) grid_bar((unsigned*)(a.ws + WS_CTL) + 128, (unsigned)(k))
__global__ void __launch_bounds__(NT, 2) mega_fwd(Args a) {
    extern __shared__ __attribute__((aligned(16))) unsigned char lds_raw[];
    LAS unsigned char* lds = (LAS unsigned char*)lds_raw;
    cg::grid_group grid = cg::this_grid();
    LAS int* slot = (LAS int*)(lds + LDS_BYTES - 64);
    grid.sync();
#ifndef NO_P0
    p0_prologue(a, lds);
#endif
    GSYNC(0);
    unsigned char* const ws0 = a.ws; const float* const x00 = a.in[0]; float* const xout0 = a.out;
    unsigned kb = 1;
    for (int ph = 1; ph <= 16; ++ph) {
        if (ph == 6 || ph == 9 || ph == 14) continue;
        unsigned char* ws = ws0; const float* x0 = x00; float* xout = xout0;
        asm volatile("" : "+s"(ws), "+s"(x0), "+s"(xout));

        const float* mod = (const float*)(ws + WS_MOD);
        bf16_t* H = (bf16_t*)(ws + WS_H); bf16_t* MIX = (bf16_t*)(ws + WS_MIX); bf16_t* BIG = (bf16_t*)(ws + WS_BIG);
        unsigned* ctl = (unsigned*)(ws + WS_CTL);
        const int layer = ph >= 9;
        const GAS float* modl = (const GAS float*)mod + (size_t)layer * 8 * 6144;
        GAS float* rowss = (GAS float*)(ws + WS_ROWSS); const GAS float* shw = (const GAS float*)(ws + WS_SHW);
        pg8::Gemm g{nullptr, nullptr, T, 0, 0, 0}; pg8::Epi E{0, 0, nullptr, 0, nullptr, nullptr, nullptr, nullptr, nullptr, nullptr, nullptr, 0};
        switch (ph) {
        case 1: norm_phase(x0, mod, 0, 1024, H); prep_phase(ws, lds); break;
        case 3: cum_phase(ws, lds); break;
        case 4:
            for (;;) { const int it = q_next(ctl, slot); if (it >= 64 + 4096) break;
                if (it < 64) gla_item(ws, lds, it >> 3, it & 7); else { const int f = it - 64; fox_item(ws, lds, f >> 9, (f >> 6) & 7, f & 63); } }
            break;
        case 11:
            for (;;) { const int it = q_next(ctl + 64, slot); if (it >= 256 + 512) break;
                if (it < 256) s5_item(ws, lds, it >> 5, it & 31); else { const int f = it - 256; sgu_item(ws, lds, f >> 6, f & 63); } }
            break;
        case 2: g.A = H; g.Bt = (const bf16_t*)(ws + WS_WIN0); g.N = LD0; g.K = D; E.mode = 0; E.O = (GAS bf16_t*)BIG; E.ldc = LD0; break;
        case 5: g.A = MIX; g.Bt = (const bf16_t*)(ws + WS_WOUT0); g.N = D; g.K = D; E.mode = 6; E.O = (GAS bf16_t*)H; E.base32 = (const GAS float*)x0; E.gate = modl + 2048; E.rowss = rowss; break;
        case 7: g.A = H; g.Bt = (const bf16_t*)(ws + WS_WB0); g.bbatch = (size_t)FFD * D * 2; g.N = FFD; g.K = D; E.mode = 5; E.sub = 1; E.O = (GAS bf16_t*)BIG; E.ldc = FFD; E.rowss = rowss; E.shw = shw; E.ldsh = FFD; break;
        case 8: g.A = BIG; g.Bt = (const bf16_t*)(ws + WS_W2_0); g.N = D; g.K = FFD; E.mode = 7; E.O = (GAS bf16_t*)H; E.gate = modl + 5120; E.rowss = rowss; break;
        case 10: g.A = H; g.Bt = (const bf16_t*)(ws + WS_WB1); g.bbatch = (size_t)LD1 * D * 2; g.N = LD1; g.K = D; E.mode = 5; E.sub = 2; E.O = (GAS bf16_t*)BIG; E.ldc = LD1; E.rowss = rowss; E.shw = shw + 8 * 4096; E.ldsh = LD1; break;
        case 12: g.A = (const bf16_t*)(ws + WS_YS5); g.Bt = (const bf16_t*)(ws + WS_WGLU); g.N = 512; g.K = 512; E.mode = 3; E.O = (GAS bf16_t*)MIX; E.Y = (const GAS bf16_t*)(ws + WS_YS5); E.bias = (const GAS float*)(ws + WS_PRM) + PR_BGLU; break;
        case 13: g.A = MIX; g.Bt = (const bf16_t*)(ws + WS_WOUT1); g.N = D; g.K = D; E.mode = 7; E.O = (GAS bf16_t*)H; E.gate = modl + 2048; E.rowss = rowss; break;
        case 15: g.A = H; g.Bt = (const bf16_t*)(ws + WS_WB2); g.bbatch = (size_t)FFD * D * 2; g.N = FFD; g.K = D; E.mode = 5; E.sub = 1; E.O = (GAS bf16_t*)BIG; E.ldc = FFD; E.rowss = rowss; E.shw = shw + 16 * 4096; E.ldsh = FFD; break;
        case 16: g.A = BIG; g.Bt = (const bf16_t*)(ws + WS_W2_1); g.N = D; g.K = FFD; E.mode = 8; E.O = (GAS bf16_t*)H; E.out32 = (GAS float*)xout; E.gate = modl + 5120; break;
        default: break;
        }
        if (g.K != 0) { pg8::StaticOrder S; S.init(T, g.N, gridDim.x, blockIdx.x); pg8::gemm_phase(lds, g, S, E); }
        if (ph != 16) { GSYNC(kb); ++kb; }
    }
}

extern "C" void kernel_launch(void* const* d_in, const int* in_sizes, int n_in, void* d_out, int out_size, void* d_ws, size_t ws_size, hipStream_t stream) {
    static int grid = 0;
    if (grid == 0) {
        if (n_in != 30 || out_size != T * D || ws_size < WS_END) { fprintf(stderr, "kernel_launch: unexpected shapes (n_in %d out %d ws %zu)\n", n_in, out_size, ws_size); grid = -1; return; }
        int dev = 0, cus = 0, per_cu = 0;
        hipGetDevice(&dev); hipDeviceGetAttribute(&cus, hipDeviceAttributeMultiprocessorCount, dev);
        hipFuncSetAttribute((const void*)mega_fwd, hipFuncAttributeMaxDynamicSharedMemorySize, LDS_BYTES);
        hipOccupancyMaxActiveBlocksPerMultiprocessor(&per_cu, (const void*)mega_fwd, NT, LDS_BYTES);
        if (per_cu < 1) { fprintf(stderr, "kernel_launch: occupancy query says %d blocks/CU\n", per_cu); per_cu = 1; }
        grid = cus * 1;
        (void)hipGetLastError();
    }
    if (grid < 0) return;
    (void)hipMemsetAsync((char*)d_ws + WS_CTL, 0, 4096, stream);
    Args a{};
    for (int i = 0; i < 30; ++i) a.in[i] = (const float*)d_in[i];
    a.out = (float*)d_out; a.ws = (unsigned char*)d_ws;
    void* args[] = {&a};
    hipError_t e = hipLaunchCooperativeKernel((const void*)mega_fwd, dim3(grid), dim3(NT), args, LDS_BYTES, stream);
    if (e != hipSuccess) fprintf(stderr, "cooperative launch failed: %s (grid %d)\n", hipGetErrorString(e), grid);
}
```

Before: 4.788 ms.

## Rebalance mixer phase: precompute GLA decay cumsums, batch FoX items, fold weight prep

The low-rank GLA decay cumsum moves out of the serial GLA chunk loop into cum_phase, where blocks 8 and up compute it in parallel and write it to a workspace buffer. The GLA loop then just loads those values and prefetches its gate values. FoX items now each cover four query blocks, and the skip bound is found up front with a ballot over per-block cumulative decay instead of being tested step by step. The adaLN weight-folding prep moves from the norm phase into the mixer work queue as extra items to fill idle blocks. Other changes: a waitcnt after the GEMM epilogue, an unused ldsbase variable, and a REPEAT_PH debug loop. These add workspace traffic and more complex scheduling.

```diff
diff --git a/kernel.hip b/kernel.hip
--- a/kernel.hip
+++ b/kernel.hip
@@ -177,6 +177,7 @@
     const size_t tstep = 2 * hstep;
     const unsigned ldsw = (unsigned)wid * 1024u;
     const int aoff = lds_byte(wr * 64 + fr, fq * 8), boff = lds_byte(wc * 32 + fr, fq * 8);
+    const unsigned ldsbase = (unsigned)(unsigned long)lds;
 #define PG8_SA(b, h) (((b) * 2 + (h)) * HTB)
 #define PG8_SB(b, h) ((4 + (b) * 2 + (h)) * HTB)
 #define PG8_STAGE(bufoff, gbase, voff) do { _Pragma("unroll") for (int _i = 0; _i < 2; ++_i) \
@@ -233,6 +234,7 @@
             PG8_WAIT_V(6); PG8_BAR; PG8_MMA(1, 1, At, B1); PG8_BAR;
         }
         E(acc, cur, wr, wc, fr, fq);
+        __builtin_amdgcn_s_waitcnt(0x0F70);
         if (!has_next) break;
 #pragma unroll
         for (int a = 0; a < 2; ++a)
@@ -372,38 +374,64 @@
     }
 }
 
-__device__ __forceinline__ void prep_phase(unsigned char* ws, LAS unsigned char* lds) {
+__device__ __forceinline__ void prep_item(unsigned char* ws, LAS unsigned char* lds, int item) {
     const int tid = otid(), lane = tid & 63, wave = tid >> 6;
     const GAS float* mod = (const GAS float*)(ws + WS_MOD);
     LAS float* sc = (LAS float*)lds; LAS float* sh = (LAS float*)(lds + 32768);
-    for (int site = 0; site < 3; ++site) {
-        const int N = (site == 1) ? LD1 : FFD, layer = site ? 1 : 0, osc = (site == 1) ? 1024 : 4096, osh = (site == 1) ? 0 : 3072;
-        const GAS bf16_t* Wt = (const GAS bf16_t*)(ws + (site == 0 ? WS_W1_0 : site == 1 ? WS_WIN1 : WS_W1_1));
-        GAS bf16_t* WB = (GAS bf16_t*)(ws + (site == 0 ? WS_WB0 : site == 1 ? WS_WB1 : WS_WB2));
-        GAS float* shw = (GAS float*)(ws + WS_SHW) + (size_t)site * 8 * 4096;
+    const int site = item < 64 ? 0 : (item < 88 ? 1 : 2), rb = item < 64 ? item : (item < 88 ? item - 64 : item - 88);
+    const int N = (site == 1) ? LD1 : FFD, layer = site ? 1 : 0, osc = (site == 1) ? 1024 : 4096, osh = (site == 1) ? 0 : 3072;
+    const GAS bf16_t* Wt = (const GAS bf16_t*)(ws + (site == 0 ? WS_W1_0 : site == 1 ? WS_WIN1 : WS_W1_1));
+    GAS bf16_t* WB = (GAS bf16_t*)(ws + (site == 0 ? WS_WB0 : site == 1 ? WS_WB1 : WS_WB2));
+    GAS float* shw = (GAS float*)(ws + WS_SHW) + (size_t)site * 8 * 4096;
+    for (int i = tid; i < 8192; i += NT) { const int b = i >> 10, k = i & 1023; const GAS float* mp = mod + (size_t)(layer * 8 + b) * 6144; sc[i] = 1.0f + mp[osc + k]; sh[i] = mp[osh + k]; }
+    __syncthreads();
+    for (int n = 64 * rb + wave; n < 64 * rb + 64; n += 8) {
+        const u32x4 w0 = *(const GAS u32x4*)(Wt + (size_t)n * D + 16 * lane), w1 = *(const GAS u32x4*)(Wt + (size_t)n * D + 16 * lane + 8);
+        float wv[16]; unpack8(w0, wv); unpack8(w1, wv + 8);
+#pragma unroll 1
+        for (int b = 0; b < 8; ++b) { float o[16]; float dot = 0.f;
+#pragma unroll
+            for (int i4 = 0; i4 < 4; ++i4) { const f32x4 s4 = *(const LAS f32x4*)(sc + b * 1024 + 16 * lane + 4 * i4), h4 = *(const LAS f32x4*)(sh + b * 1024 + 16 * lane + 4 * i4);
+#pragma unroll
+                for (int j = 0; j < 4; ++j) { o[4 * i4 + j] = wv[4 * i4 + j] * s4[j]; dot += wv[4 * i4 + j] * h4[j]; } }
+            u32x4 p0, p1; p0.x = pkbf(o[0], o[1]); p0.y = pkbf(o[2], o[3]); p0.z = pkbf(o[4], o[5]); p0.w = pkbf(o[6], o[7]); p1.x = pkbf(o[8], o[9]); p1.y = pkbf(o[10], o[11]); p1.z = pkbf(o[12], o[13]); p1.w = pkbf(o[14], o[15]);
+            GAS bf16_t* dst = WB + ((size_t)b * N + n) * D + 16 * lane; *(GAS u32x4*)dst = p0; *(GAS u32x4*)(dst + 8) = p1;
+#pragma unroll
+            for (int o2 = 1; o2 < 64; o2 <<= 1) dot += __shfl_xor(dot, o2);
+            if (lane == 0) shw[(size_t)b * N + n] = dot; }
+    }
+}
+
+__device__ __forceinline__ void cum_phase(unsigned char* ws, LAS unsigned char* lds) {
+    if (blockIdx.x >= 8) {
+        const int tid = otid(), lane = tid & 63, w = __builtin_amdgcn_readfirstlane(tid >> 6);
+        const GAS bf16_t* P0 = (const GAS bf16_t*)(ws + WS_BIG); GAS float* BC = (GAS float*)(ws + WS_H); const GAS float* prm = (const GAS float*)(ws + WS_PRM);
+        LAS float* wl = (LAS float*)lds; LAS float* blr = (LAS float*)(lds + 32768);
+        for (int i = tid; i < 8192; i += NT) wl[i] = prm[PR_WLR + i];
+        blr[tid] = prm[PR_BLR + tid];
         __syncthreads();
-        for (int i = tid; i < 8192; i += NT) { const int b = i >> 10, k = i & 1023; const GAS float* mp = mod + (size_t)(layer * 8 + b) * 6144; sc[i] = 1.0f + mp[osc + k]; sh[i] = mp[osh + k]; }
-        __syncthreads();
-        for (int n = blockIdx.x * 8 + wave; n < N; n += gridDim.x * 8) {
-            const u32x4 w0 = *(const GAS u32x4*)(Wt + (size_t)n * D + 16 * lane), w1 = *(const GAS u32x4*)(Wt + (size_t)n * D + 16 * lane + 8);
-            float wv[16]; unpack8(w0, wv); unpack8(w1, wv + 8);
+        for (int item = blockIdx.x - 8; item < T / 64; item += gridDim.x - 8) {
+            const size_t m = (size_t)item * 64 + lane;
+            const u32x4 rl0 = *(const GAS u32x4*)(P0 + m * LD0 + C_LR), rl1 = *(const GAS u32x4*)(P0 + m * LD0 + C_LR + 8);
+            float glr[16]; unpack8(rl0, glr); unpack8(rl1, glr + 8);
 #pragma unroll 1
-            for (int b = 0; b < 8; ++b) { float o[16]; float dot = 0.f;
-#pragma unroll
-                for (int i4 = 0; i4 < 4; ++i4) { const f32x4 s4 = *(const LAS f32x4*)(sc + b * 1024 + 16 * lane + 4 * i4), h4 = *(const LAS f32x4*)(sh + b * 1024 + 16 * lane + 4 * i4);
-#pragma unroll
-                    for (int j = 0; j < 4; ++j) { o[4 * i4 + j] = wv[4 * i4 + j] * s4[j]; dot += wv[4 * i4 + j] * h4[j]; } }
-                u32x4 p0, p1; p0.x = pkbf(o[0], o[1]); p0.y = pkbf(o[2], o[3]); p0.z = pkbf(o[4], o[5]); p0.w = pkbf(o[6], o[7]); p1.x = pkbf(o[8], o[9]); p1.y = pkbf(o[10], o[11]); p1.z = pkbf(o[12], o[13]); p1.w = pkbf(o[14], o[15]);
-                GAS bf16_t* dst = WB + ((size_t)b * N + n) * D + 16 * lane; *(GAS u32x4*)dst = p0; *(GAS u32x4*)(dst + 8) = p1;
-#pragma unroll
-                for (int o2 = 1; o2 < 64; o2 <<= 1) dot += __shfl_xor(dot, o2);
-                if (lane == 0) shw[(size_t)b * N + n] = dot; }
-        }
-    }
-}
-
-__device__ __forceinline__ void cum_phase(unsigned char* ws, LAS unsigned char* lds) {
-    if (blockIdx.x >= 8) return;
+            for (int h = 0; h < 8; ++h) {
+                f32x4 z0 = *(const LAS f32x4*)(blr + 64 * h + 8 * w), z1 = *(const LAS f32x4*)(blr + 64 * h + 8 * w + 4);
+#pragma unroll
+                for (int r = 0; r < 16; ++r) { const f32x4 w0 = *(const LAS f32x4*)(wl + r * 512 + 64 * h + 8 * w), w1 = *(const LAS f32x4*)(wl + r * 512 + 64 * h + 8 * w + 4); z0 += w0 * glr[r]; z1 += w1 * glr[r]; }
+                float bc[8];
+#pragma unroll
+                for (int j = 0; j < 4; ++j) { bc[j] = logsig(z0[j]) * 0.0625f; bc[4 + j] = logsig(z1[j]) * 0.0625f; }
+#pragma unroll
+                for (int d = 1; d < 64; d <<= 1) {
+#pragma unroll
+                    for (int j = 0; j < 8; ++j) { const float o = __shfl_up(bc[j], d); if (lane >= d) bc[j] += o; } }
+                GAS float* dst = BC + m * 512 + 64 * h + 8 * w;
+                *(GAS f32x4*)dst = (f32x4){bc[0], bc[1], bc[2], bc[3]}; *(GAS f32x4*)(dst + 4) = (f32x4){bc[4], bc[5], bc[6], bc[7]};
+            }
+        }
+        return;
+    }
     const int b = blockIdx.x, tid = otid(), lane = tid & 63, wave = tid >> 6;
     const bf16_t* P0 = (const bf16_t*)(ws + WS_BIG); float* cum = (float*)(ws + WS_CUM);
     LAS float* wt = (LAS float*)lds;
@@ -444,13 +472,11 @@
 
 __device__ __forceinline__ void gla_item(unsigned char* ws, LAS unsigned char* lds, int b, int h) {
     const int tid = otid(), lane = tid & 63, w = __builtin_amdgcn_readfirstlane(tid >> 6), c = lane & 15, q = lane >> 4;
-    const GAS bf16_t* P0 = (const GAS bf16_t*)(ws + WS_BIG); GAS bf16_t* MIX = (GAS bf16_t*)(ws + WS_MIX); const GAS float* prm = (const GAS float*)(ws + WS_PRM);
+    const GAS bf16_t* P0 = (const GAS bf16_t*)(ws + WS_BIG); GAS bf16_t* MIX = (GAS bf16_t*)(ws + WS_MIX); const GAS float* BC = (const GAS float*)(ws + WS_H); const GAS float* prm = (const GAS float*)(ws + WS_PRM);
     LAS bf16_t* Qp = (LAS bf16_t*)(lds); LAS bf16_t* Kp = (LAS bf16_t*)(lds + 9216); LAS bf16_t* Kt = (LAS bf16_t*)(lds + 18432); LAS bf16_t* Vt = (LAS bf16_t*)(lds + 27648);
     LAS bf16_t* Pm = (LAS bf16_t*)(lds + 36864); LAS bf16_t* St = (LAS bf16_t*)(lds + 46080); LAS float* dec = (LAS float*)(lds + 55296);
     LAS float* wl = (LAS float*)(lds + 55552); LAS float* blr = (LAS float*)(lds + 59648);
     for (int i = tid; i < 2304; i += NT) ((LAS unsigned*)St)[i] = 0u;
-    for (int i = tid; i < 1024; i += NT) wl[i] = prm[PR_WLR + (i >> 6) * 512 + 64 * h + (i & 63)];
-    if (tid < 64) blr[tid] = prm[PR_BLR + 64 * h + tid];
     float gain[16];
 #pragma unroll
     for (int vi = 0; vi < 4; ++vi)
@@ -460,27 +486,25 @@
 #pragma unroll
     for (int vi = 0; vi < 4; ++vi) sacc[vi] = (f32x4){0.f, 0.f, 0.f, 0.f};
     const size_t rowbase = (size_t)b * SEQ;
-    u32x4 rq, rk, rv, rl0, rl1;
-    { const GAS bf16_t* p = P0 + (rowbase + lane) * LD0; rq = *(const GAS u32x4*)(p + C_GQ + 64 * h + 8 * w); rk = *(const GAS u32x4*)(p + C_GK + 64 * h + 8 * w); rv = *(const GAS u32x4*)(p + C_GV + 64 * h + 8 * w);
-      rl0 = *(const GAS u32x4*)(p + C_LR); rl1 = *(const GAS u32x4*)(p + C_LR + 8); }
+    u32x4 rq, rk, rv; f32x4 rb0, rb1, re0, re1; u32x2 rg[4];
+#define GLA_LOAD(ch_) do { const size_t m_ = rowbase + 64 * (ch_) + lane; const GAS bf16_t* p = P0 + m_ * LD0; \
+        rq = *(const GAS u32x4*)(p + C_GQ + 64 * h + 8 * w); rk = *(const GAS u32x4*)(p + C_GK + 64 * h + 8 * w); rv = *(const GAS u32x4*)(p + C_GV + 64 * h + 8 * w); \
+        const GAS float* pb = BC + m_ * 512 + 64 * h + 8 * w; rb0 = *(const GAS f32x4*)pb; rb1 = *(const GAS f32x4*)(pb + 4); \
+        const GAS float* pe = BC + (rowbase + 64 * (ch_) + 63) * 512 + 64 * h + 8 * w; re0 = *(const GAS f32x4*)pe; re1 = *(const GAS f32x4*)(pe + 4); \
+        if (w < 4) { const GAS bf16_t* pg = P0 + (rowbase + 64 * (ch_) + 16 * w + c) * LD0 + C_GG + 64 * h + 4 * q; _Pragma("unroll") for (int vi_ = 0; vi_ < 4; ++vi_) rg[vi_] = *(const GAS u32x2*)(pg + 16 * vi_); } } while (0)
+    GLA_LOAD(0);
     __syncthreads();
     for (int ch = 0; ch < 128; ++ch) {
+        u32x2 gcur[4];
+#pragma unroll
+        for (int vi = 0; vi < 4; ++vi) gcur[vi] = rg[vi];
         {
-            float glr[16]; unpack8(rl0, glr); unpack8(rl1, glr + 8);
-            f32x4 z0 = *(const LAS f32x4*)(blr + 8 * w), z1 = *(const LAS f32x4*)(blr + 8 * w + 4);
-#pragma unroll
-            for (int r = 0; r < 16; ++r) { const f32x4 w0 = *(const LAS f32x4*)(wl + r * 64 + 8 * w), w1 = *(const LAS f32x4*)(wl + r * 64 + 8 * w + 4); z0 += w0 * glr[r]; z1 += w1 * glr[r]; }
-            float bc[8];
-#pragma unroll
-            for (int j = 0; j < 4; ++j) { bc[j] = logsig(z0[j]) * 0.0625f; bc[4 + j] = logsig(z1[j]) * 0.0625f; }
-#pragma unroll
-            for (int d = 1; d < 64; d <<= 1) {
-#pragma unroll
-                for (int j = 0; j < 8; ++j) { const float o = __shfl_up(bc[j], d); if (lane >= d) bc[j] += o; } }
+            const float bc[8] = {rb0[0], rb0[1], rb0[2], rb0[3], rb1[0], rb1[1], rb1[2], rb1[3]};
+            const float ble[8] = {re0[0], re0[1], re0[2], re0[3], re1[0], re1[1], re1[2], re1[3]};
             float qf[8], kf[8]; unpack8(rq, qf); unpack8(rk, kf);
             float qp[8], kp[8], kpp[8], bl[8];
 #pragma unroll
-            for (int j = 0; j < 8; ++j) { bl[j] = __shfl(bc[j], 63); qp[j] = qf[j] * 0.125f * __expf(bc[j]); kp[j] = kf[j] * __expf(-bc[j]); kpp[j] = kf[j] * __expf(bl[j] - bc[j]); }
+            for (int j = 0; j < 8; ++j) { bl[j] = ble[j]; qp[j] = qf[j] * 0.125f * __expf(bc[j]); kp[j] = kf[j] * __expf(-bc[j]); kpp[j] = kf[j] * __expf(bl[j] - bc[j]); }
             u32x4 wq, wk; wq.x = pkbf(qp[0], qp[1]); wq.y = pkbf(qp[2], qp[3]); wq.z = pkbf(qp[4], qp[5]); wq.w = pkbf(qp[6], qp[7]);
             wk.x = pkbf(kp[0], kp[1]); wk.y = pkbf(kp[2], kp[3]); wk.z = pkbf(kp[4], kp[5]); wk.w = pkbf(kp[6], kp[7]);
             *(LAS u32x4*)(Qp + lane * 72 + 8 * w) = wq; *(LAS u32x4*)(Kp + lane * 72 + 8 * w) = wk;
@@ -491,8 +515,7 @@
 #pragma unroll
                 for (int j = 0; j < 8; ++j) dec[8 * w + j] = __expf(bl[j]); }
         }
-        if (ch + 1 < 128) { const GAS bf16_t* p = P0 + (rowbase + 64 * (ch + 1) + lane) * LD0; rq = *(const GAS u32x4*)(p + C_GQ + 64 * h + 8 * w); rk = *(const GAS u32x4*)(p + C_GK + 64 * h + 8 * w); rv = *(const GAS u32x4*)(p + C_GV + 64 * h + 8 * w);
-            rl0 = *(const GAS u32x4*)(p + C_LR); rl1 = *(const GAS u32x4*)(p + C_LR + 8); }
+        if (ch + 1 < 128) GLA_LOAD(ch + 1);
         BAR_LDS();
         f32x4 oacc[4];
         {
@@ -524,7 +547,7 @@
             const float r = rsqrtf(ssq * (1.0f / 64.0f) + EPS);
             const size_t m = rowbase + 64 * ch + 16 * w + c;
 #pragma unroll
-            for (int vi = 0; vi < 4; ++vi) { const u32x2 gw = *(const GAS u32x2*)(P0 + m * LD0 + C_GG + 64 * h + 16 * vi + 4 * q);
+            for (int vi = 0; vi < 4; ++vi) { const u32x2 gw = gcur[vi];
                 const float g0 = bflo(gw.x), g1 = bfhi(gw.x), g2 = bflo(gw.y), g3 = bfhi(gw.y);
                 u32x2 ow; ow.x = pkbf(oacc[vi][0] * r * gain[vi * 4 + 0] * siluf_(g0), oacc[vi][1] * r * gain[vi * 4 + 1] * siluf_(g1));
                 ow.y = pkbf(oacc[vi][2] * r * gain[vi * 4 + 2] * siluf_(g2), oacc[vi][3] * r * gain[vi * 4 + 3] * siluf_(g3));
@@ -543,7 +566,8 @@
     }
 }
 
-__device__ __forceinline__ void fox_item(unsigned char* ws, LAS unsigned char* lds, int b, int h, int qi) {
+#undef GLA_LOAD
+__device__ __forceinline__ void fox_item(unsigned char* ws, LAS unsigned char* lds, int b, int h, int qg) {
     const int tid = otid(), lane = tid & 63, w = __builtin_amdgcn_readfirstlane(tid >> 6), c = lane & 15, q = lane >> 4;
     const GAS bf16_t* P0 = (const GAS bf16_t*)(ws + WS_BIG); GAS bf16_t* MIX = (GAS bf16_t*)(ws + WS_MIX);
     const GAS float* cumb = (const GAS float*)(ws + WS_CUM) + (size_t)(b * 8 + h) * SEQ;
@@ -553,85 +577,96 @@
 #pragma unroll
     for (int o = 1; o < 64; o <<= 1) { mq = fmaxf(mq, __shfl_xor(mq, o)); mk = fmaxf(mk, __shfl_xor(mk, o)); }
     const float B2 = 16.0f * mq * mk * 1.001f;
-    const int t0 = 128 * qi, t = t0 + 16 * w + c; const size_t rowbase = (size_t)b * SEQ, m = rowbase + t;
-    const float cum_t0 = cumb[t0], cum_t = cumb[t];
-    bf16x8 qf[2];
-    { const u32x4 r0 = *(const GAS u32x4*)(P0 + m * LD0 + C_FQ + 64 * h + 8 * q), r1 = *(const GAS u32x4*)(P0 + m * LD0 + C_FQ + 64 * h + 8 * q + 32);
-      float f[16]; unpack8(r0, f); unpack8(r1, f + 8); float ss = 0.f;
-#pragma unroll
-      for (int e = 0; e < 16; ++e) ss += f[e] * f[e];
-      ss += __shfl_xor(ss, 16); ss += __shfl_xor(ss, 32);
-      const float r = rsqrtf(ss * (1.0f / 64.0f) + EPS) * 0.125f;
-#pragma unroll
-      for (int kk = 0; kk < 2; ++kk) { float g[8];
-#pragma unroll
-          for (int e = 0; e < 8; ++e) g[e] = f[8 * kk + e] * r * gq[8 * q + 32 * kk + e];
-          u32x4 pw; pw.x = pkbf(g[0], g[1]); pw.y = pkbf(g[2], g[3]); pw.z = pkbf(g[4], g[5]); pw.w = pkbf(g[6], g[7]); qf[kk] = as_bf16x8(pw); } }
-    f32x4 oacc[4];
-#pragma unroll
-    for (int di = 0; di < 4; ++di) oacc[di] = (f32x4){0.f, 0.f, 0.f, 0.f};
-    float mrun = -1e30f, lpart = 0.f;
     const int srow = tid >> 3, dc = tid & 7;
-    float gkr[8];
-#pragma unroll
-    for (int e = 0; e < 8; ++e) gkr[e] = gk[8 * dc + e];
-    int j = 2 * qi + 1;
-    u32x4 rk, rv; float rc;
-    { const size_t ms = rowbase + 64 * j + srow; rk = *(const GAS u32x4*)(P0 + ms * LD0 + C_FK + 64 * h + 8 * dc); rv = *(const GAS u32x4*)(P0 + ms * LD0 + C_FV + 64 * h + 8 * dc); rc = cumb[64 * j + srow]; }
-    for (;;) {
-        { float f[8]; unpack8(rk, f); float ss = 0.f;
-#pragma unroll
-          for (int e = 0; e < 8; ++e) ss += f[e] * f[e];
-          ss += __shfl_xor(ss, 1); ss += __shfl_xor(ss, 2); ss += __shfl_xor(ss, 4);
-          const float r = rsqrtf(ss * (1.0f / 64.0f) + EPS);
-#pragma unroll
-          for (int e = 0; e < 8; ++e) f[e] = f[e] * r * gkr[e];
-          u32x4 pw; pw.x = pkbf(f[0], f[1]); pw.y = pkbf(f[2], f[3]); pw.z = pkbf(f[4], f[5]); pw.w = pkbf(f[6], f[7]);
-          *(LAS u32x4*)(Kn + srow * 72 + 8 * dc) = pw;
-          const unsigned vv[4] = {rv.x, rv.y, rv.z, rv.w};
-#pragma unroll
-          for (int e = 0; e < 8; ++e) Vt[(8 * dc + e) * 72 + srow] = (bf16_t)((e & 1) ? (vv[e >> 1] >> 16) : (vv[e >> 1] & 0xffffu));
-          if (dc == 0) cumk[srow] = rc; }
-        const int jn = j - 1;
-        bool cont = jn >= 0;
-        if (cont && jn < 2 * qi) cont = (B2 + cum_t0 - cumb[64 * jn + 63]) >= -110.0f;
-        if (cont) { const size_t ms = rowbase + 64 * jn + srow; rk = *(const GAS u32x4*)(P0 + ms * LD0 + C_FK + 64 * h + 8 * dc); rv = *(const GAS u32x4*)(P0 + ms * LD0 + C_FV + 64 * h + 8 * dc); rc = cumb[64 * jn + srow]; }
-        BAR_LDS();
-        if (!(j == 2 * qi + 1 && w < 4)) {
-            float sv[4][4]; float mx = -1e30f;
-#pragma unroll
-            for (int si = 0; si < 4; ++si) { f32x4 acc = (f32x4){0.f, 0.f, 0.f, 0.f};
-                const bf16x8 k0 = *(const LAS bf16x8*)(Kn + (16 * si + c) * 72 + 8 * q), k1 = *(const LAS bf16x8*)(Kn + (16 * si + c) * 72 + 8 * q + 32);
-                acc = MFMA16(k0, qf[0], acc); acc = MFMA16(k1, qf[1], acc);
-                const f32x4 ck = *(const LAS f32x4*)(cumk + 16 * si + 4 * q);
-#pragma unroll
-                for (int jj = 0; jj < 4; ++jj) { float lg = acc[jj] + (cum_t - ck[jj]); if (j >= 2 * qi && (64 * j + 16 * si + 4 * q + jj) > t) lg = -1e30f; sv[si][jj] = lg; mx = fmaxf(mx, lg); } }
-            mx = fmaxf(mx, __shfl_xor(mx, 16)); mx = fmaxf(mx, __shfl_xor(mx, 32));
-            const float mnew = fmaxf(mrun, mx), alpha = __expf(mrun - mnew); mrun = mnew;
-            float ps = 0.f;
-#pragma unroll
-            for (int si = 0; si < 4; ++si)
-#pragma unroll
-                for (int jj = 0; jj < 4; ++jj) { sv[si][jj] = __expf(sv[si][jj] - mnew); ps += sv[si][jj]; }
-            lpart = lpart * alpha + ps;
-#pragma unroll
-            for (int di = 0; di < 4; ++di) oacc[di] *= alpha;
-#pragma unroll
-            for (int kk = 0; kk < 2; ++kk) { u32x4 pw; pw.x = pkbf(sv[2 * kk][0], sv[2 * kk][1]); pw.y = pkbf(sv[2 * kk][2], sv[2 * kk][3]); pw.z = pkbf(sv[2 * kk + 1][0], sv[2 * kk + 1][1]); pw.w = pkbf(sv[2 * kk + 1][2], sv[2 * kk + 1][3]);
-                const bf16x8 pf = as_bf16x8(pw);
-#pragma unroll
-                for (int di = 0; di < 4; ++di) { const u32x2 va = *(const LAS u32x2*)(Vt + (16 * di + c) * 72 + 32 * kk + 4 * q), vb = *(const LAS u32x2*)(Vt + (16 * di + c) * 72 + 32 * kk + 16 + 4 * q);
-                    u32x4 vw; vw.x = va.x; vw.y = va.y; vw.z = vb.x; vw.w = vb.y; oacc[di] = MFMA16(as_bf16x8(vw), pf, oacc[di]); } }
-        }
-        BAR_LDS();
-        if (!cont) break;
-        j = jn;
-    }
-    float l = lpart; l += __shfl_xor(l, 16); l += __shfl_xor(l, 32);
-    const float inv = 1.0f / l;
-#pragma unroll
-    for (int di = 0; di < 4; ++di) { u32x2 ow; ow.x = pkbf(oacc[di][0] * inv, oacc[di][1] * inv); ow.y = pkbf(oacc[di][2] * inv, oacc[di][3] * inv);
-        *(GAS u32x2*)(MIX + m * D + 512 + 64 * h + 16 * di + 4 * q) = ow; }
+    float gkr[8], gqr[16];
+#pragma unroll
+    for (int e2 = 0; e2 < 8; ++e2) { gkr[e2] = gk[8 * dc + e2]; gqr[e2] = gq[8 * q + e2]; gqr[8 + e2] = gq[8 * q + 32 + e2]; }
+    const size_t rowbase = (size_t)b * SEQ;
+    for (int qi = 4 * qg; qi < 4 * qg + 4; ++qi) {
+        const int t0 = 128 * qi, t = t0 + 16 * w + c; const size_t m = rowbase + t;
+        int j = 2 * qi + 1;
+        const u32x4 r0 = *(const GAS u32x4*)(P0 + m * LD0 + C_FQ + 64 * h + 8 * q), r1 = *(const GAS u32x4*)(P0 + m * LD0 + C_FQ + 64 * h + 8 * q + 32);
+        const float cum_t0 = cumb[t0], cum_t = cumb[t];
+        const int jl0 = 2 * qi - 1 - lane; const float ce0 = (jl0 >= 0) ? cumb[64 * jl0 + 63] : 0.f;
+        u32x4 rk, rv; float rc;
+        { const size_t ms = rowbase + 64 * j + srow; rk = *(const GAS u32x4*)(P0 + ms * LD0 + C_FK + 64 * h + 8 * dc); rv = *(const GAS u32x4*)(P0 + ms * LD0 + C_FV + 64 * h + 8 * dc); rc = cumb[64 * j + srow]; }
+        int nbelow = 0;
+        { const bool skp = (jl0 < 0) || ((B2 + cum_t0 - ce0) < -110.0f); const unsigned long long mk0 = __ballot(skp);
+          if (mk0) nbelow = __ffsll((long long)mk0) - 1;
+          else { nbelow = 64;
+              for (int basej = 2 * qi - 1 - 64; basej >= 0; basej -= 64) { const int jl = basej - lane; const float ce = (jl >= 0) ? cumb[64 * jl + 63] : 0.f;
+                  const bool sk2 = (jl < 0) || ((B2 + cum_t0 - ce) < -110.0f); const unsigned long long mk2 = __ballot(sk2);
+                  if (mk2) { nbelow += __ffsll((long long)mk2) - 1; break; } nbelow += 64; } } }
+        const int jlo = 2 * qi - nbelow;
+        bf16x8 qf[2];
+        { float f[16]; unpack8(r0, f); unpack8(r1, f + 8); float ss = 0.f;
+#pragma unroll
+          for (int e2 = 0; e2 < 16; ++e2) ss += f[e2] * f[e2];
+          ss += __shfl_xor(ss, 16); ss += __shfl_xor(ss, 32);
+          const float r = rsqrtf(ss * (1.0f / 64.0f) + EPS) * 0.125f;
+#pragma unroll
+          for (int kk = 0; kk < 2; ++kk) { float g[8];
+#pragma unroll
+              for (int e2 = 0; e2 < 8; ++e2) g[e2] = f[8 * kk + e2] * r * gqr[8 * kk + e2];
+              u32x4 pw; pw.x = pkbf(g[0], g[1]); pw.y = pkbf(g[2], g[3]); pw.z = pkbf(g[4], g[5]); pw.w = pkbf(g[6], g[7]); qf[kk] = as_bf16x8(pw); } }
+        f32x4 oacc[4];
+#pragma unroll
+        for (int di = 0; di < 4; ++di) oacc[di] = (f32x4){0.f, 0.f, 0.f, 0.f};
+        float mrun = -1e30f, lpart = 0.f;
+        for (;;) {
+            { float f[8]; unpack8(rk, f); float ss = 0.f;
+#pragma unroll
+              for (int e2 = 0; e2 < 8; ++e2) ss += f[e2] * f[e2];
+              ss += __shfl_xor(ss, 1); ss += __shfl_xor(ss, 2); ss += __shfl_xor(ss, 4);
+              const float r = rsqrtf(ss * (1.0f / 64.0f) + EPS);
+#pragma unroll
+              for (int e2 = 0; e2 < 8; ++e2) f[e2] = f[e2] * r * gkr[e2];
+              u32x4 pw; pw.x = pkbf(f[0], f[1]); pw.y = pkbf(f[2], f[3]); pw.z = pkbf(f[4], f[5]); pw.w = pkbf(f[6], f[7]);
+              *(LAS u32x4*)(Kn + srow * 72 + 8 * dc) = pw;
+              const unsigned vv[4] = {rv.x, rv.y, rv.z, rv.w};
+#pragma unroll
+              for (int e2 = 0; e2 < 8; ++e2) Vt[(8 * dc + e2) * 72 + srow] = (bf16_t)((e2 & 1) ? (vv[e2 >> 1] >> 16) : (vv[e2 >> 1] & 0xffffu));
+              if (dc == 0) cumk[srow] = rc; }
+            const int jn = j - 1;
+            const bool cont = jn >= jlo;
+            if (cont) { const size_t ms = rowbase + 64 * jn + srow; rk = *(const GAS u32x4*)(P0 + ms * LD0 + C_FK + 64 * h + 8 * dc); rv = *(const GAS u32x4*)(P0 + ms * LD0 + C_FV + 64 * h + 8 * dc); rc = cumb[64 * jn + srow]; }
+            BAR_LDS();
+            if (!(j == 2 * qi + 1 && w < 4)) {
+                float sv[4][4]; float mx = -1e30f;
+#pragma unroll
+                for (int si = 0; si < 4; ++si) { f32x4 acc = (f32x4){0.f, 0.f, 0.f, 0.f};
+                    const bf16x8 k0 = *(const LAS bf16x8*)(Kn + (16 * si + c) * 72 + 8 * q), k1 = *(const LAS bf16x8*)(Kn + (16 * si + c) * 72 + 8 * q + 32);
+                    acc = MFMA16(k0, qf[0], acc); acc = MFMA16(k1, qf[1], acc);
+                    const f32x4 ck = *(const LAS f32x4*)(cumk + 16 * si + 4 * q);
+#pragma unroll
+                    for (int jj = 0; jj < 4; ++jj) { float lg = acc[jj] + (cum_t - ck[jj]); if (j >= 2 * qi && (64 * j + 16 * si + 4 * q + jj) > t) lg = -1e30f; sv[si][jj] = lg; mx = fmaxf(mx, lg); } }
+                mx = fmaxf(mx, __shfl_xor(mx, 16)); mx = fmaxf(mx, __shfl_xor(mx, 32));
+                const float mnew = fmaxf(mrun, mx), alpha = __expf(mrun - mnew); mrun = mnew;
+                float ps = 0.f;
+#pragma unroll
+                for (int si = 0; si < 4; ++si)
+#pragma unroll
+                    for (int jj = 0; jj < 4; ++jj) { sv[si][jj] = __expf(sv[si][jj] - mnew); ps += sv[si][jj]; }
+                lpart = lpart * alpha + ps;
+#pragma unroll
+                for (int di = 0; di < 4; ++di) oacc[di] *= alpha;
+#pragma unroll
+                for (int kk = 0; kk < 2; ++kk) { u32x4 pw; pw.x = pkbf(sv[2 * kk][0], sv[2 * kk][1]); pw.y = pkbf(sv[2 * kk][2], sv[2 * kk][3]); pw.z = pkbf(sv[2 * kk + 1][0], sv[2 * kk + 1][1]); pw.w = pkbf(sv[2 * kk + 1][2], sv[2 * kk + 1][3]);
+                    const bf16x8 pf = as_bf16x8(pw);
+#pragma unroll
+                    for (int di = 0; di < 4; ++di) { const u32x2 va = *(const LAS u32x2*)(Vt + (16 * di + c) * 72 + 32 * kk + 4 * q), vb = *(const LAS u32x2*)(Vt + (16 * di + c) * 72 + 32 * kk + 16 + 4 * q);
+                        u32x4 vw; vw.x = va.x; vw.y = va.y; vw.z = vb.x; vw.w = vb.y; oacc[di] = MFMA16(as_bf16x8(vw), pf, oacc[di]); } }
+            }
+            BAR_LDS();
+            if (!cont) break;
+            j = jn;
+        }
+        float l = lpart; l += __shfl_xor(l, 16); l += __shfl_xor(l, 32);
+        const float inv = 1.0f / l;
+#pragma unroll
+        for (int di = 0; di < 4; ++di) { u32x2 ow; ow.x = pkbf(oacc[di][0] * inv, oacc[di][1] * inv); ow.y = pkbf(oacc[di][2] * inv, oacc[di][3] * inv);
+            *(GAS u32x2*)(MIX + m * D + 512 + 64 * h + 16 * di + 4 * q) = ow; }
+    }
 }
 
 __device__ __forceinline__ void s5_item(unsigned char* ws, LAS unsigned char* lds, int b, int g) {
@@ -765,16 +800,21 @@
         const int layer = ph >= 9;
         const GAS float* modl = (const GAS float*)mod + (size_t)layer * 8 * 6144;
         GAS float* rowss = (GAS float*)(ws + WS_ROWSS); const GAS float* shw = (const GAS float*)(ws + WS_SHW);
+#ifndef REPEAT_PH
+#define REPEAT_PH -1
+#endif
+        for (int rep = 0; rep < ((ph == REPEAT_PH) ? 2 : 1); ++rep) {
         pg8::Gemm g{nullptr, nullptr, T, 0, 0, 0}; pg8::Epi E{0, 0, nullptr, 0, nullptr, nullptr, nullptr, nullptr, nullptr, nullptr, nullptr, 0};
         switch (ph) {
-        case 1: norm_phase(x0, mod, 0, 1024, H); prep_phase(ws, lds); break;
+        case 1: norm_phase(x0, mod, 0, 1024, H); break;
         case 3: cum_phase(ws, lds); break;
         case 4:
-            for (;;) { const int it = q_next(ctl, slot); if (it >= 64 + 4096) break;
-                if (it < 64) gla_item(ws, lds, it >> 3, it & 7); else { const int f = it - 64; fox_item(ws, lds, f >> 9, (f >> 6) & 7, f & 63); } }
+            for (;;) { const int it = q_next(ctl + 256 * rep, slot); if (it >= 64 + 1024 + 152) break;
+                if (it < 64) gla_item(ws, lds, it >> 3, it & 7); else if (it < 64 + 1024) { const int f = it - 64; fox_item(ws, lds, f >> 7, (f >> 4) & 7, f & 15); }
+                else prep_item(ws, lds, it - 64 - 1024); }
             break;
         case 11:
-            for (;;) { const int it = q_next(ctl + 64, slot); if (it >= 256 + 512) break;
+            for (;;) { const int it = q_next(ctl + 64 + 256 * rep, slot); if (it >= 256 + 512) break;
                 if (it < 256) s5_item(ws, lds, it >> 5, it & 31); else { const int f = it - 256; sgu_item(ws, lds, f >> 6, f & 63); } }
             break;
         case 2: g.A = H; g.Bt = (const bf16_t*)(ws + WS_WIN0); g.N = LD0; g.K = D; E.mode = 0; E.O = (GAS bf16_t*)BIG; E.ldc = LD0; break;
@@ -789,6 +829,7 @@
         default: break;
         }
         if (g.K != 0) { pg8::StaticOrder S; S.init(T, g.N, gridDim.x, blockIdx.x); pg8::gemm_phase(lds, g, S, E); }
+        }
         if (ph != 16) { GSYNC(kb); ++kb; }
     }
 }
```

Measured after the change: 4.633 ms. -3.2%, faster.
